# Kernel optimization log

Hardware: AMD Instinct MI355X
Metric: run time of the kernel (lower is better)

Reference implementation:

```python
"""Hybrid post-norm (DeepNorm) diffusion backbone over a flattened latent grid with a context prefix.

Layers alternate token mixers (layer i uses mixer i mod 2), each followed by a SwiGLU FFN:
  mixer 0: 2-D neighbourhood attention (min(8,ROWS) x 16 clamped window, learned per-head 2-D
           relative-position bias) where latent queries also see all context keys in the same softmax;
  mixer 1: multi-scale centred mean pooling (windows 2/4/8/16 on four channel groups, minus the
           token), per-group linear map and per-channel scale; context pooled as its own sequence.
Every sub-layer: x <- LayerNorm(alpha * x + gate * f(x * (1 + scale) + shift)), with (shift, scale, gate)
from SiLU(c) (latent) or SiLU(c_ctx) (context) through the layer's adaLN linear map.

Inputs:  x (BATCH, SEQ, D_MODEL), c (BATCH, D_MODEL), ctx (BATCH, CTX_LEN, D_MODEL), c_ctx (D_MODEL,)
         plus per-layer parameters (see setup_inputs).
Output:  latent stream (BATCH, SEQ, D_MODEL).
"""
import jax, jax.numpy as jnp
from jax import lax
import numpy as np

D_MODEL = 2048
BATCH = 4
SEQ = 4096
DEPTH = 4

CTX_LEN = 256
GRID_W = 64
N_MIXERS = 2
N_HEADS = 16
HEAD_DIM = D_MODEL // N_HEADS
WIN_ROWS = 8
WIN_COLS = 16
Q_COLS = 16
K_COLS = Q_COLS + WIN_COLS
POOL_WINDOWS = (2, 4, 8, 16)
N_POOL_GROUPS = len(POOL_WINDOWS)
POOL_GROUP = D_MODEL // N_POOL_GROUPS
D_FF = -(-8 * D_MODEL // (3 * 256)) * 256
N_ADA = 6
LN_EPS = 1e-5
DN_ALPHA = (2 * DEPTH) ** 0.25
DN_BETA = (8 * DEPTH) ** -0.25
N_NA_LAYERS = len([i for i in range(DEPTH) if i % N_MIXERS == 0])
N_POOL_LAYERS = DEPTH - N_NA_LAYERS


def layer_norm(x, g, b):
    xf = x.astype(jnp.float32)
    mu = xf.mean(-1, keepdims=True)
    var = jnp.square(xf - mu).mean(-1, keepdims=True)
    y = (xf - mu) * lax.rsqrt(var + LN_EPS) * g.astype(jnp.float32) + b.astype(jnp.float32)
    return y.astype(x.dtype)


def ada_params(cond, w, b):
    return jnp.split(jax.nn.silu(cond) @ w + b, N_ADA, axis=-1)


def modulate(x, shift, scale):
    return x * (1 + scale) + shift


def split_heads(t):
    return t.reshape(*t.shape[:-1], N_HEADS, HEAD_DIM)


def neighbourhood_attention(q, k, v, k_ctx, v_ctx, rpb):
    B, L = q.shape[0], q.shape[1]
    rows = L // GRID_W
    kr = min(WIN_ROWS, rows)
    n_cb = GRID_W // Q_COLS
    scale = HEAD_DIM ** -0.5
    q_col = np.arange(GRID_W).reshape(n_cb, Q_COLS)
    win_start = np.clip(q_col - WIN_COLS // 2, 0, GRID_W - WIN_COLS)
    band_start = np.clip(np.arange(n_cb) * Q_COLS - WIN_COLS // 2, 0, GRID_W - K_COLS)
    key_col_np = band_start[:, None] + np.arange(K_COLS)
    kc = key_col_np[:, None, :]
    col_ok = (kc >= win_start[:, :, None]) & (kc < win_start[:, :, None] + WIN_COLS)
    col_ok = jnp.asarray(col_ok)[:, :, None, :]
    dc_idx = jnp.asarray(np.clip(kc - q_col[:, :, None] + WIN_COLS - 1, 0, 2 * WIN_COLS - 2))[:, :, None, :]
    key_col = jnp.asarray(key_col_np)
    qg = q.reshape(B, rows, GRID_W, N_HEADS, HEAD_DIM)
    kg = k.reshape(B, rows, GRID_W, N_HEADS, HEAD_DIM)
    vg = v.reshape(B, rows, GRID_W, N_HEADS, HEAD_DIM)
    n_win = kr * K_COLS

    def row_block(r):
        r0 = jnp.clip(r - kr // 2, 0, rows - kr)
        q_blk = lax.dynamic_index_in_dim(qg, r, axis=1, keepdims=False).reshape(B, n_cb, Q_COLS, N_HEADS, HEAD_DIM)
        k_blk = lax.dynamic_slice_in_dim(kg, r0, kr, axis=1)[:, :, key_col]
        v_blk = lax.dynamic_slice_in_dim(vg, r0, kr, axis=1)[:, :, key_col]
        dr_idx = (r0 + jnp.arange(kr) - r + WIN_ROWS - 1)[None, None, :, None]
        bias = rpb[:, dr_idx, dc_idx]
        s_win = jnp.einsum('bjqhd,brjkhd->bhjqrk', q_blk, k_blk).astype(jnp.float32) * scale
        s_win = jnp.where(col_ok, s_win + bias.astype(jnp.float32), -jnp.inf)
        s_win = s_win.reshape(B, N_HEADS, n_cb, Q_COLS, n_win)
        s_ctx = jnp.einsum('bjqhd,bchd->bhjqc', q_blk, k_ctx).astype(jnp.float32) * scale
        p = jax.nn.softmax(jnp.concatenate([s_win, s_ctx], axis=-1), axis=-1).astype(v.dtype)
        p_win = p[..., :n_win].reshape(B, N_HEADS, n_cb, Q_COLS, kr, K_COLS)
        p_ctx = p[..., n_win:]
        o = (jnp.einsum('bhjqrk,brjkhd->bjqhd', p_win, v_blk)
             + jnp.einsum('bhjqc,bchd->bjqhd', p_ctx, v_ctx))
        return o.reshape(B, GRID_W, D_MODEL)

    o = lax.map(row_block, jnp.arange(rows))
    return jnp.moveaxis(o, 0, 1).reshape(B, L, D_MODEL)


def context_attention(q_ctx, k_ctx, v_ctx):
    B, C = q_ctx.shape[0], q_ctx.shape[1]
    s = jnp.einsum('bqhd,bkhd->bhqk', q_ctx, k_ctx).astype(jnp.float32) * HEAD_DIM ** -0.5
    p = jax.nn.softmax(s, axis=-1).astype(v_ctx.dtype)
    return jnp.einsum('bhqk,bkhd->bqhd', p, v_ctx).reshape(B, C, D_MODEL)


def multiscale_pool(h, w_pool, scale):
    B, L, _ = h.shape
    hf = h.astype(jnp.float32)
    csum = jnp.concatenate([jnp.zeros_like(hf[:, :1]), lax.cumsum(hf, axis=1)], axis=1)
    t = np.arange(L)
    groups = []
    for g, w in enumerate(POOL_WINDOWS):
        lo = np.clip(t - w // 2, 0, L)
        hi = np.clip(t - w // 2 + w, 0, L)
        sl = slice(g * POOL_GROUP, (g + 1) * POOL_GROUP)
        cg = csum[..., sl]
        mean = (cg[:, hi] - cg[:, lo]) / jnp.asarray(hi - lo, dtype=jnp.float32)[:, None]
        groups.append(mean - hf[..., sl])
    pooled = jnp.stack(groups, axis=2).astype(h.dtype)
    y = jnp.einsum('blgc,gcd->blgd', pooled, w_pool).reshape(B, L, D_MODEL)
    return y * scale


def swiglu(h, w_in, w_out):
    gate, up = jnp.split(h @ w_in, 2, axis=-1)
    return (jax.nn.silu(gate) * up) @ w_out


def setup_inputs(seed: int = 0) -> dict:
    key = jax.random.key(seed)
    ks = jax.random.split(key, 20)
    f32 = jnp.float32

    def nrm(k, shape, s):
        return jax.random.normal(k, shape, f32) * s

    v_scale = jnp.concatenate([jnp.ones((2 * D_MODEL,), f32), jnp.full((D_MODEL,), DN_BETA, f32)])
    return {
        "x": nrm(ks[0], (BATCH, SEQ, D_MODEL), 1.0),
        "c": nrm(ks[1], (BATCH, D_MODEL), 1.0),
        "ctx": nrm(ks[2], (BATCH, CTX_LEN, D_MODEL), 1.0),
        "c_ctx": nrm(ks[3], (D_MODEL,), 1.0),
        "ada_w": nrm(ks[4], (DEPTH, D_MODEL, N_ADA * D_MODEL), 0.5 * D_MODEL ** -0.5),
        "ada_b": nrm(ks[5], (DEPTH, N_ADA * D_MODEL), 0.02),
        "ln_mix_g": 1.0 + nrm(ks[6], (DEPTH, D_MODEL), 0.02),
        "ln_mix_b": nrm(ks[7], (DEPTH, D_MODEL), 0.02),
        "ln_ffn_g": 1.0 + nrm(ks[8], (DEPTH, D_MODEL), 0.02),
        "ln_ffn_b": nrm(ks[9], (DEPTH, D_MODEL), 0.02),
        "na_w_qkv": nrm(ks[10], (N_NA_LAYERS, D_MODEL, 3 * D_MODEL), D_MODEL ** -0.5) * v_scale,
        "na_w_o": nrm(ks[11], (N_NA_LAYERS, D_MODEL, D_MODEL), DN_BETA * D_MODEL ** -0.5),
        "na_rpb": nrm(ks[12], (N_NA_LAYERS, N_HEADS, 2 * WIN_ROWS - 1, 2 * WIN_COLS - 1), 0.1),
        "pool_w": nrm(ks[13], (N_POOL_LAYERS, N_POOL_GROUPS, POOL_GROUP, POOL_GROUP), DN_BETA * POOL_GROUP ** -0.5),
        "pool_scale": 1.0 + nrm(ks[14], (N_POOL_LAYERS, D_MODEL), 0.05),
        "ffn_w_in": nrm(ks[15], (DEPTH, D_MODEL, 2 * D_FF), D_MODEL ** -0.5),
        "ffn_w_out": nrm(ks[16], (DEPTH, D_FF, D_MODEL), DN_BETA * D_FF ** -0.5),
    }


def reference(x, c, ctx, c_ctx, ada_w, ada_b, ln_mix_g, ln_mix_b, ln_ffn_g, ln_ffn_b,
              na_w_qkv, na_w_o, na_rpb, pool_w, pool_scale, ffn_w_in, ffn_w_out):
    last_na = max(i for i in range(DEPTH) if i % N_MIXERS == 0)
    xc = ctx
    for i in range(DEPTH):
        use_na = i % N_MIXERS == 0
        j = i // N_MIXERS
        update_ctx = i < last_na
        sh1, sc1, g1, sh2, sc2, g2 = [m[:, None, :] for m in ada_params(c, ada_w[i], ada_b[i])]
        h = modulate(x, sh1, sc1)
        if update_ctx or use_na:
            csh1, csc1, cg1, csh2, csc2, cg2 = ada_params(c_ctx, ada_w[i], ada_b[i])
            hc = modulate(xc, csh1, csc1)
        if use_na:
            w_qkv = na_w_qkv[j]
            q, k, v = [split_heads(t) for t in jnp.split(h @ w_qkv, 3, axis=-1)]
            k_c, v_c = [split_heads(t) for t in jnp.split(hc @ w_qkv[:, D_MODEL:], 2, axis=-1)]
            y = neighbourhood_attention(q, k, v, k_c, v_c, na_rpb[j]) @ na_w_o[j]
            if update_ctx:
                q_c = split_heads(hc @ w_qkv[:, :D_MODEL])
                yc = context_attention(q_c, k_c, v_c) @ na_w_o[j]
        else:
            y = multiscale_pool(h, pool_w[j], pool_scale[j])
            if update_ctx:
                yc = multiscale_pool(hc, pool_w[j], pool_scale[j])
        x = layer_norm(DN_ALPHA * x + g1 * y, ln_mix_g[i], ln_mix_b[i])
        x = layer_norm(DN_ALPHA * x + g2 * swiglu(modulate(x, sh2, sc2), ffn_w_in[i], ffn_w_out[i]),
                       ln_ffn_g[i], ln_ffn_b[i])
        if update_ctx:
            xc = layer_norm(DN_ALPHA * xc + cg1 * yc, ln_mix_g[i], ln_mix_b[i])
            xc = layer_norm(DN_ALPHA * xc + cg2 * swiglu(modulate(xc, csh2, csc2), ffn_w_in[i], ffn_w_out[i]),
                            ln_ffn_g[i], ln_ffn_b[i])
    return x
```

## Files before the change

kernel.hip:

```cpp
#include <hip/hip_runtime.h>
#include <cstdio>
#include <cstdint>

#ifndef MK_ONE_LAUNCH
#define MK_ONE_LAUNCH 1
#endif

namespace pg8 {
#define PG8_LAS __attribute__((address_space(3)))
typedef unsigned short bf16_t;
typedef short bf16x8 __attribute__((ext_vector_type(8)));
typedef float f32x4 __attribute__((ext_vector_type(4)));
typedef unsigned u32x4 __attribute__((ext_vector_type(4)));
constexpr int BM = 256, BK = 64, HALF = 128, HTB = HALF * BK * 2  , STAGE_BYTES = 8 * HTB, NXCD = 8, WGM = 8;

__host__ __device__ __forceinline__ int lds_byte(int r, int c) { const int st = (r >> 4) * 2 + (c >> 5), rr = r & 15, cc = c & 31, ob = rr * 64 + cc * 2; return st * 1024 + (ob ^ (((ob >> 9) & 1) << 5)); }
__host__ __device__ __forceinline__ void stage_rc(int b, int& R, int& C) { const int st = b / 1024, sb = b % 1024, swz = sb ^ (((sb >> 9) & 1) << 5); R = (st >> 1) * 16 + swz / 64; C = (st & 1) * 32 + (swz % 64) / 2; }
__host__ __device__ __forceinline__ int perm32(int rho) { const int n = rho >> 4, i = rho & 15; return 8 * (i >> 2) + 4 * n + (i & 3); }

__device__ __forceinline__ int opaque_v(int v) { asm volatile("" : "+v"(v)); return v; }
struct Unit { int pm, pn; };
struct Gemm { const bf16_t* A; const bf16_t* Bt; int M, N, K, lda, ldb, grp_pn, grp_k; };

struct StaticOrder {
    int nM, nN, nwg, G, c;
    __host__ __device__ void init(int M, int N, int G_, int c_) { nM = M / BM; nN = N / BM; nwg = nM * nN; G = G_; c = c_; }
    __host__ __device__ bool next(int i, Unit& u) const {
        const long L = (long)i * G + c; if (L >= nwg) return false;
        int wgid = (int)L; { const int q = nwg / NXCD, r = nwg % NXCD, xcd = wgid % NXCD, off = wgid / NXCD; wgid = (xcd < r ? xcd * (q + 1) : r * (q + 1) + (xcd - r) * q) + off; }
        const int nig = WGM * nN, gid = wgid / nig, fm = gid * WGM, gsz = (nM - fm) < WGM ? (nM - fm) : WGM;
        u.pm = fm + ((wgid % nig) % gsz); u.pn = (wgid % nig) / gsz; return true;
    }
    __device__ __forceinline__ void a_ready(const Unit&) const {}
    __device__ __forceinline__ void done(const Unit&) const {}
};

__device__ __forceinline__ unsigned cvt_pk_bf16(float lo, float hi) { unsigned r; asm volatile("v_cvt_pk_bf16_f32 %0, %1, %2" : "=v"(r) : "v"(lo), "v"(hi)); return r; }

struct EpiBf16 {
    static constexpr bool PERM = true, AFTER_DRAIN = false;
    bf16_t* O; int ldc;
    __device__ __forceinline__ void operator()(const f32x4 (&acc)[2][2][4][2], const Unit& u, int wr, int wc, int fr, int fq) const {
        const int row0 = u.pm * BM + wr * 64 + fr; const int col0 = u.pn * BM + wc * 32 + 8 * fq;
#pragma unroll
        for (int ai = 0; ai < 2; ++ai)
#pragma unroll
            for (int m = 0; m < 4; ++m) { bf16_t* rowp = O + (size_t)(row0 + ai * HALF + m * 16) * ldc + col0;
#pragma unroll
                for (int bj = 0; bj < 2; ++bj) { const f32x4 v0 = acc[ai][bj][m][0], v1 = acc[ai][bj][m][1];
                    u32x4 w; w.x = cvt_pk_bf16(v0[0], v0[1]); w.y = cvt_pk_bf16(v0[2], v0[3]); w.z = cvt_pk_bf16(v1[0], v1[1]); w.w = cvt_pk_bf16(v1[2], v1[3]);
                    *(u32x4*)(rowp + bj * HALF) = w; } }
    }
};
struct EpiSwiGLU {
    static constexpr bool PERM = true, AFTER_DRAIN = false;
    bf16_t* O; int ldc;
    __device__ __forceinline__ float act(float g, float u) const { return g * u * __builtin_amdgcn_rcpf(1.0f + __builtin_amdgcn_exp2f(g * -1.44269504089f)); }
    __device__ __forceinline__ void operator()(const f32x4 (&acc)[2][2][4][2], const Unit& u, int wr, int wc, int fr, int fq) const {
        const int row0 = u.pm * BM + wr * 64 + fr; const int col0 = u.pn * HALF + wc * 32 + 8 * fq;
#pragma unroll
        for (int ai = 0; ai < 2; ++ai)
#pragma unroll
            for (int m = 0; m < 4; ++m) { bf16_t* rowp = O + (size_t)(row0 + ai * HALF + m * 16) * ldc + col0;
                const f32x4 g0 = acc[ai][0][m][0], g1 = acc[ai][0][m][1], u0 = acc[ai][1][m][0], u1 = acc[ai][1][m][1];
                u32x4 w; w.x = cvt_pk_bf16(act(g0[0], u0[0]), act(g0[1], u0[1])); w.y = cvt_pk_bf16(act(g0[2], u0[2]), act(g0[3], u0[3]));
                w.z = cvt_pk_bf16(act(g1[0], u1[0]), act(g1[1], u1[1])); w.w = cvt_pk_bf16(act(g1[2], u1[2]), act(g1[3], u1[3]));
                *(u32x4*)rowp = w; }
    }
};
struct EpiRes {
    static constexpr bool PERM = false, AFTER_DRAIN = false;
    float* X; float* Xo; int ldx; const float* gate; int gate_stride; const float* colscale; float alpha;
    __device__ __forceinline__ void operator()(const f32x4 (&acc)[2][2][4][2], const Unit& u, int wr, int wc, int fr, int fq) const {
        const int row0 = u.pm * BM + wr * 64 + fr, col0 = u.pn * BM + wc * 32 + 4 * fq;
        const int cond = u.pm < 64 ? (u.pm >> 4) : 4;
        const float* gp = gate + (size_t)cond * gate_stride + col0;
        f32x4 gv[2][2];
#pragma unroll
        for (int bj = 0; bj < 2; ++bj)
#pragma unroll
            for (int n = 0; n < 2; ++n) { gv[bj][n] = *(const f32x4*)(gp + bj * HALF + n * 16); if (colscale) gv[bj][n] = gv[bj][n] * *(const f32x4*)(colscale + col0 + bj * HALF + n * 16); }
#pragma unroll
        for (int ai = 0; ai < 2; ++ai) {
            f32x4 xv[4][2][2];
#pragma unroll
            for (int m = 0; m < 4; ++m) { const float* rowp = X + (size_t)(row0 + ai * HALF + m * 16) * ldx + col0;
#pragma unroll
                for (int bj = 0; bj < 2; ++bj)
#pragma unroll
                    for (int n = 0; n < 2; ++n) xv[m][bj][n] = *(const f32x4*)(rowp + bj * HALF + n * 16); }
#pragma unroll
            for (int m = 0; m < 4; ++m) { float* rowo = Xo + (size_t)(row0 + ai * HALF + m * 16) * ldx + col0;
#pragma unroll
                for (int bj = 0; bj < 2; ++bj)
#pragma unroll
                    for (int n = 0; n < 2; ++n) *(f32x4*)(rowo + bj * HALF + n * 16) = xv[m][bj][n] * alpha + gv[bj][n] * acc[ai][bj][m][n]; }
            asm volatile("" ::: "memory"); }
    }
};

template <class Epi, class Sched, bool ALIGN_EPI = false, bool SP2 = false>
__device__ __forceinline__ void gemm_phase(PG8_LAS unsigned char* lds, const Gemm g, const Sched& S, const Epi& E) {
    const int tid = opaque_v(threadIdx.x), wid = __builtin_amdgcn_readfirstlane(tid >> 6), lane = tid & 63, wr = wid >> 2, wc = wid & 3, fr = lane & 15, fq = lane >> 4;
    const int K = g.K, nt = K / BK;
    unsigned voffA[2], voffB[2];
#pragma unroll
    for (int i = 0; i < 2; ++i) { int R, C; stage_rc(tid * 16 + i * 8192, R, C); const int Rb = Epi::PERM ? ((R & ~31) + perm32(R & 31)) : R;
        voffA[i] = (unsigned)(R * g.lda + C) * 2u; voffB[i] = (unsigned)(Rb * g.ldb + C) * 2u; }
    const size_t kstep = (size_t)(BK * 2);
    const size_t hstepA = (size_t)HALF * g.lda * 2, hstepB = (size_t)HALF * g.ldb * 2;
    const size_t tstepA = 2 * hstepA, tstepB = 2 * hstepB;
    const unsigned ldsw = (unsigned)wid * 1024u;
    const int aoff = lds_byte(wr * 64 + fr, fq * 8), boff = lds_byte(wc * 32 + fr, fq * 8);
#define PG8_SA(b, h) (((b) * 2 + (h)) * HTB)
#define PG8_SB(b, h) ((4 + (b) * 2 + (h)) * HTB)
#define PG8_STAGE(bufoff, gbase, voff) do { _Pragma("unroll") for (int _i = 0; _i < 2; ++_i) \
        __builtin_amdgcn_global_load_lds((const unsigned*)((const char*)(gbase) + (voff)[_i]), (PG8_LAS unsigned*)(lds + (bufoff) + ldsw + _i * 8192), 16, 0, 0); } while (0)
#define PG8_LDA(dst, b, h) do { _Pragma("unroll") for (int m = 0; m < 4; ++m) _Pragma("unroll") for (int k = 0; k < 2; ++k) dst[m][k] = *(const PG8_LAS bf16x8*)(lds + PG8_SA(b, h) + aoff + m * 2048 + k * 1024); } while (0)
#define PG8_LDB(dst, b, h) do { _Pragma("unroll") for (int n = 0; n < 2; ++n) _Pragma("unroll") for (int k = 0; k < 2; ++k) dst[n][k] = *(const PG8_LAS bf16x8*)(lds + PG8_SB(b, h) + boff + n * 2048 + k * 1024); } while (0)
#define PG8_MMA(ai, bj, At, Bt) do { __builtin_amdgcn_s_setprio(1); _Pragma("unroll") for (int m = 0; m < 4; ++m) _Pragma("unroll") for (int n = 0; n < 2; ++n) _Pragma("unroll") for (int k = 0; k < 2; ++k) \
        acc[ai][bj][m][n] = __builtin_amdgcn_mfma_f32_16x16x32_bf16(Bt[n][k], At[m][k], acc[ai][bj][m][n], 0, 0, 0); __builtin_amdgcn_s_setprio(0); } while (0)
#define PG8_WAIT_V(n) asm volatile("s_waitcnt vmcnt(" #n ")" ::: "memory")
#define PG8_WAIT_L(n) asm volatile("s_waitcnt lgkmcnt(" #n ")" ::: "memory")
#define PG8_BAR __builtin_amdgcn_s_barrier()
#define PG8_SCHED __builtin_amdgcn_sched_barrier(0)
#define PG8_AOF(u) ((size_t)(u).pm * tstepA + (g.grp_pn ? (size_t)((u).pn / g.grp_pn) * (size_t)g.grp_k * 2 : (size_t)0))
    Unit cur, nxt; int ui = 0;
    if (!S.next(0, cur)) return;
    f32x4 acc[2][2][4][2];
#pragma unroll
    for (int a = 0; a < 2; ++a)
#pragma unroll
        for (int b = 0; b < 2; ++b)
#pragma unroll
            for (int m = 0; m < 4; ++m)
#pragma unroll
                for (int n = 0; n < 2; ++n) acc[a][b][m][n] = (f32x4){0.f, 0.f, 0.f, 0.f};
    bf16x8 At[4][2], B0[2][2], B1[2][2];
    const char* cA = (const char*)g.A + PG8_AOF(cur); const char* cB = (const char*)g.Bt + (size_t)cur.pn * tstepB;
    S.a_ready(cur);
    if constexpr (SP2) {
        PG8_STAGE(PG8_SB(0, 0), cB, voffB); PG8_STAGE(PG8_SB(0, 1), cB + hstepB, voffB); PG8_STAGE(PG8_SA(0, 0), cA, voffA); PG8_STAGE(PG8_SA(0, 1), cA + hstepA, voffA);
        if (wr == 1) PG8_BAR;
        PG8_WAIT_V(2); PG8_BAR;
        PG8_STAGE(PG8_SB(1, 0), cB + kstep, voffB); PG8_STAGE(PG8_SA(1, 0), cA + kstep, voffA); PG8_STAGE(PG8_SB(1, 1), cB + hstepB + kstep, voffB);
        PG8_WAIT_V(6); PG8_BAR;
    } else {
        PG8_STAGE(PG8_SB(0, 0), cB, voffB); PG8_STAGE(PG8_SA(0, 0), cA, voffA); PG8_STAGE(PG8_SB(0, 1), cB + hstepB, voffB); PG8_STAGE(PG8_SA(0, 1), cA + hstepA, voffA);
        if (wr == 1) PG8_BAR;
        PG8_WAIT_V(4); PG8_BAR;
        PG8_STAGE(PG8_SB(1, 0), cB + kstep, voffB); PG8_STAGE(PG8_SA(1, 0), cA + kstep, voffA); PG8_STAGE(PG8_SB(1, 1), cB + hstepB + kstep, voffB);
        PG8_WAIT_V(6); PG8_BAR;
    }
    for (;;) {
        const bool has_next = S.next(ui + 1, nxt);
        const char* nA = has_next ? (const char*)g.A + PG8_AOF(nxt) : cA; const char* nB = has_next ? (const char*)g.Bt + (size_t)nxt.pn * tstepB : cB;
        for (int t = 0; t < nt; t += 2) {
            const bool last = (t == nt - 2);
            const char* a1 = cA + (size_t)(t + 1) * kstep;
            const char* a2 = last ? nA : cA + (size_t)(t + 2) * kstep; const char* b2 = last ? nB : cB + (size_t)(t + 2) * kstep;
            const char* a3 = a2 + kstep; const char* b3 = b2 + kstep;
            if (last && has_next) S.a_ready(nxt);
            if constexpr (SP2) {
            PG8_LDB(B0, 0, 0); PG8_LDB(B1, 0, 1); PG8_SCHED; PG8_LDA(At, 0, 0); PG8_STAGE(PG8_SA(1, 1), a1 + hstepA, voffA);
            PG8_WAIT_V(8); PG8_WAIT_L(0); PG8_BAR; PG8_MMA(0, 0, At, B0); PG8_MMA(0, 1, At, B1); PG8_BAR; PG8_SCHED;
            PG8_LDA(At, 0, 1); PG8_STAGE(PG8_SB(0, 0), b2, voffB); PG8_STAGE(PG8_SB(0, 1), b2 + hstepB, voffB); PG8_STAGE(PG8_SA(0, 0), a2, voffA);
            PG8_WAIT_V(8); PG8_WAIT_L(0); PG8_BAR; PG8_MMA(1, 0, At, B0); PG8_MMA(1, 1, At, B1); PG8_BAR; PG8_SCHED;
            PG8_LDB(B0, 1, 0); PG8_LDB(B1, 1, 1); PG8_SCHED; PG8_LDA(At, 1, 0); PG8_STAGE(PG8_SA(0, 1), a2 + hstepA, voffA);
            PG8_WAIT_V(8); PG8_WAIT_L(0); PG8_BAR; PG8_MMA(0, 0, At, B0); PG8_MMA(0, 1, At, B1); PG8_BAR; PG8_SCHED;
            PG8_LDA(At, 1, 1); PG8_STAGE(PG8_SB(1, 0), b3, voffB); PG8_STAGE(PG8_SB(1, 1), b3 + hstepB, voffB); PG8_STAGE(PG8_SA(1, 0), a3, voffA);
            PG8_WAIT_V(8); PG8_WAIT_L(0); PG8_BAR; PG8_MMA(1, 0, At, B0); PG8_MMA(1, 1, At, B1); PG8_BAR; PG8_SCHED;
            } else {
            PG8_LDB(B0, 0, 0); PG8_SCHED; PG8_LDA(At, 0, 0); PG8_STAGE(PG8_SA(1, 1), a1 + hstepA, voffA);
            PG8_WAIT_L(8); PG8_BAR; PG8_WAIT_L(0); PG8_MMA(0, 0, At, B0); PG8_BAR; PG8_SCHED;
            PG8_LDB(B1, 0, 1); PG8_STAGE(PG8_SB(0, 0), b2, voffB);
            PG8_BAR; PG8_WAIT_L(0); PG8_MMA(0, 1, At, B1); PG8_BAR;
            PG8_LDA(At, 0, 1); PG8_STAGE(PG8_SA(0, 0), a2, voffA);
            PG8_BAR; PG8_WAIT_L(0); PG8_MMA(1, 0, At, B0); PG8_BAR; PG8_SCHED;
            PG8_STAGE(PG8_SB(0, 1), b2 + hstepB, voffB);
            PG8_WAIT_V(6); PG8_BAR; PG8_MMA(1, 1, At, B1); PG8_BAR;
            PG8_LDB(B0, 1, 0); PG8_SCHED; PG8_LDA(At, 1, 0); PG8_STAGE(PG8_SA(0, 1), a2 + hstepA, voffA);
            PG8_WAIT_L(8); PG8_BAR; PG8_WAIT_L(0); PG8_MMA(0, 0, At, B0); PG8_BAR; PG8_SCHED;
            PG8_LDB(B1, 1, 1); PG8_STAGE(PG8_SB(1, 0), b3, voffB);
            PG8_BAR; PG8_WAIT_L(0); PG8_MMA(0, 1, At, B1); PG8_BAR;
            PG8_LDA(At, 1, 1); PG8_STAGE(PG8_SA(1, 0), a3, voffA);
            PG8_BAR; PG8_WAIT_L(0); PG8_MMA(1, 0, At, B0); PG8_BAR; PG8_SCHED;
            PG8_STAGE(PG8_SB(1, 1), b3 + hstepB, voffB);
            PG8_WAIT_V(6); PG8_BAR; PG8_MMA(1, 1, At, B1); PG8_BAR;
            }
        }
        if constexpr (ALIGN_EPI) { if (wr == 0) PG8_BAR; }
        if constexpr (!Epi::AFTER_DRAIN) { E(acc, cur, wr, wc, fr, fq); S.done(cur); }
        if (!has_next) break;
#pragma unroll
        for (int a = 0; a < 2; ++a)
#pragma unroll
            for (int b = 0; b < 2; ++b)
#pragma unroll
                for (int m = 0; m < 4; ++m)
#pragma unroll
                    for (int n = 0; n < 2; ++n) acc[a][b][m][n] = (f32x4){0.f, 0.f, 0.f, 0.f};
        cur = nxt; cA = nA; cB = nB; ++ui;
        if constexpr (ALIGN_EPI) { if (wr == 1) PG8_BAR; }
    }
    PG8_WAIT_V(0);
    if constexpr (!ALIGN_EPI) { if (wr == 0) PG8_BAR; }
    PG8_BAR;
#undef PG8_AOF
#undef PG8_SA
#undef PG8_SB
#undef PG8_STAGE
#undef PG8_LDA
#undef PG8_LDB
#undef PG8_MMA
#undef PG8_WAIT_V
#undef PG8_WAIT_L
#undef PG8_BAR
#undef PG8_SCHED
}
}

constexpr int NWAVES = 8;
constexpr int D = 2048, BATCH = 4, SEQ = 4096, DEPTH = 4, CTXL = 256, GRIDW = 64, NH = 16, HD = 128;
constexpr int DFF = 5632, NADA = 6;
constexpr int ML = BATCH * SEQ;
constexpr int MC = BATCH * CTXL;
constexpr int MR = ML + MC;
constexpr int NCOND = BATCH + 1;
constexpr int ADAW = NADA * D;
constexpr float LN_EPS = 1e-5f;
constexpr float DN_ALPHA = 1.6817928305074290f;
constexpr float ATT_SCALE = 0.08838834764831845f;
constexpr int KSPLIT = 32;

constexpr size_t MiB = 1u << 20;
constexpr size_t WS_CTL = 0, CTL_ZERO_BYTES = 1 * MiB;
constexpr size_t WS_ADA = 1 * MiB;
constexpr size_t WS_PART = 2 * MiB;
constexpr size_t WS_WQKV = 34 * MiB;
constexpr size_t WS_WO = 82 * MiB;
constexpr size_t WS_WPOOL = 98 * MiB;
constexpr size_t WS_WIN = 102 * MiB;
constexpr size_t WS_WOUT = 278 * MiB;
constexpr size_t WS_X = 366 * MiB;
constexpr size_t WS_H = 502 * MiB;
constexpr size_t WS_QKV = 570 * MiB;
constexpr size_t WS_O = 774 * MiB;
constexpr size_t WS_ACT = 842 * MiB;
constexpr size_t WS_DUMX = 1030 * MiB;
constexpr size_t WS_DUMH = 1166 * MiB;
constexpr size_t WS_END = 1234 * MiB;
constexpr int CW_TMO = 0, CW_CODE = 1;
constexpr int CW_BAR = 4096;

constexpr int RING_OFF = 0, RING_BYTES = 131072;
constexpr int LDSCTL_OFF = RING_BYTES, MISC_OFF = LDSCTL_OFF + 320;
constexpr int LDS_BYTES = 147456;

#define GAS __attribute__((address_space(1)))
#define LAS __attribute__((address_space(3)))
typedef unsigned short bf16;
typedef unsigned v4u __attribute__((ext_vector_type(4)));
typedef unsigned v2u __attribute__((ext_vector_type(2)));
typedef float f32x4 __attribute__((ext_vector_type(4)));
typedef GAS unsigned gu32;
#define RLX_AGENT __ATOMIC_RELAXED, __HIP_MEMORY_SCOPE_AGENT
#define LDS_WAIT() asm volatile("s_waitcnt lgkmcnt(0)" ::: "memory")
#define VM_WAIT() asm volatile("s_waitcnt vmcnt(0)" ::: "memory")
__device__ __forceinline__ unsigned f2bf(float f) { unsigned u = __builtin_bit_cast(unsigned, f); return (u + 0x7fffu + ((u >> 16) & 1u)) >> 16; }
__device__ __forceinline__ unsigned pk2(float lo, float hi) { return f2bf(lo) | (f2bf(hi) << 16); }
__device__ __forceinline__ float bf_lo(unsigned w) { return __builtin_bit_cast(float, w << 16); }
__device__ __forceinline__ float bf_hi(unsigned w) { return __builtin_bit_cast(float, w & 0xffff0000u); }

#define XB_TMO      128
#define XB_XCNT(j)  (256  + 64 * (j))
#define XB_XSUB(j)  (1280 + 64 * (j))
#define XB_XGEN(j)  (2304 + 64 * (j))
#define XB_TOP      3328
#define XB_TOPGEN   3392
#define XCD_BAR_WORDS 3456
#define XB_SPIN_CAP (1u << 18)

__device__ __forceinline__ unsigned xb_ld(unsigned* p)              { return __hip_atomic_load(p, __ATOMIC_RELAXED, __HIP_MEMORY_SCOPE_AGENT); }
__device__ __forceinline__ unsigned xb_add(unsigned* p, unsigned v) { return __hip_atomic_fetch_add(p, v, __ATOMIC_RELAXED, __HIP_MEMORY_SCOPE_AGENT); }
__device__ __forceinline__ unsigned xb_xcc_id() { return (unsigned)__builtin_amdgcn_s_getreg((3 << 11) | 20) & 0xFu; }
#define XB_SPIN(cond, bar) do { unsigned _sp = 0; while (cond) { __builtin_amdgcn_s_sleep(1); \
    if ((++_sp & 255u) == 0u) { if (xb_ld(&(bar)[XB_TMO])) break; if (_sp > XB_SPIN_CAP) { atomicAdd(&(bar)[XB_TMO], 1u); break; } } } } while (0)

struct XcdBarrier { unsigned* bar; unsigned x; volatile LAS unsigned* st; };

__device__ __forceinline__ XcdBarrier xcd_barrier_post(unsigned* bar, volatile LAS unsigned* st) {
    XcdBarrier b; b.bar = bar; b.x = xb_xcc_id(); b.st = st;
    if (threadIdx.x == 0) (void)xb_add(&bar[XB_XCNT(b.x)], 1u);
    return b;
}
__device__ __forceinline__ void xcd_barrier_complete(unsigned* bar, unsigned x, unsigned& nloc, unsigned& nx) {
    const unsigned G = gridDim.x * gridDim.y * gridDim.z;
    unsigned sum, cnt, mine, sp = 0u;
    for (;;) {
        sum = 0u; cnt = 0u; mine = 0u;
#pragma unroll
        for (unsigned j = 0; j < 16; ++j) { const unsigned c = xb_ld(&bar[XB_XCNT(j)]); sum += c; cnt += (c > 0u) ? 1u : 0u; mine = (j == x) ? c : mine; }
        if (sum == G) break;
        __builtin_amdgcn_s_sleep(1);
        if ((++sp & 255u) == 0u) { if (xb_ld(&bar[XB_TMO])) break; if (sp > XB_SPIN_CAP) { atomicAdd(&bar[XB_TMO], 1u); break; } }
    }
    nloc = mine > 0u ? mine : 1u; nx = cnt > 0u ? cnt : 1u;
}
__device__ __forceinline__ void xcd_barrier(const XcdBarrier& b) {
    asm volatile("s_waitcnt vmcnt(0)" ::: "memory");
    __syncthreads();
    if (threadIdx.x == 0) {
        unsigned* bar = b.bar;
        __builtin_amdgcn_s_waitcnt(0);
        unsigned nloc = b.st[0], nx = b.st[1];
        if (nloc == 0u) { xcd_barrier_complete(bar, b.x, nloc, nx); b.st[0] = nloc; b.st[1] = nx; }
        const unsigned old = xb_add(&bar[XB_XSUB(b.x)], 1u);
        const unsigned gen = old / nloc;
        if (old + 1u == (gen + 1u) * nloc) {
            __builtin_amdgcn_fence(__ATOMIC_RELEASE, "agent");
            asm volatile("s_waitcnt vmcnt(0)" ::: "memory");
            const unsigned og = xb_add(&bar[XB_TOP], 1u);
            const unsigned tg = og / nx;
            if (og + 1u == (tg + 1u) * nx) xb_add(&bar[XB_TOPGEN], 1u);
            else XB_SPIN(xb_ld(&bar[XB_TOPGEN]) == tg, bar);
            __builtin_amdgcn_fence(__ATOMIC_ACQUIRE, "agent");
            xb_add(&bar[XB_XGEN(b.x)], 1u);
            asm volatile("s_waitcnt vmcnt(0)" ::: "memory");
        } else {
            XB_SPIN(xb_ld(&bar[XB_XGEN(b.x)]) == gen, bar);
            __builtin_amdgcn_fence(__ATOMIC_ACQUIRE, "agent");
            asm volatile("s_waitcnt vmcnt(0)" ::: "memory");
        }
    }
    __syncthreads();
}

struct Args {
    const float *x, *c, *ctx, *c_ctx, *ada_w, *ada_b, *ln_mix_g, *ln_mix_b, *ln_ffn_g, *ln_ffn_b, *na_w_qkv, *na_w_o, *na_rpb, *pool_w, *pool_scale, *ffn_w_in, *ffn_w_out;
    float* out; unsigned char* ws; int ph_lo, ph_hi;
};
struct Frame {
    LAS unsigned char* lds;
    volatile LAS unsigned* MISC;
    gu32* ctl;
    int tid, lane, wave;
    int vcu, G;
};

__device__ __forceinline__ float wave_sum(float v) {
#pragma unroll
    for (int o = 1; o < 64; o <<= 1) v += __shfl_xor(v, o);
    return v;
}
__device__ __forceinline__ float silu_f(float v) { return v / (1.0f + __expf(-v)); }

__device__ __forceinline__ void transpose_item(const float* W, int N, bf16* WT, int ldt, int drow0, LAS float* scr, int k0, int n0, int lane) {
#pragma unroll 8
    for (int i = 0; i < 32; ++i) { const int kk = 2 * i + (lane >> 5); scr[kk * 33 + (lane & 31)] = W[(size_t)(k0 + kk) * N + n0 + (lane & 31)]; }
    LDS_WAIT(); asm volatile("" ::: "memory");
    const int c = lane & 7;
#pragma unroll
    for (int j = 0; j < 4; ++j) { const int n = (lane >> 3) + 8 * j; const LAS float* s = scr + (8 * c) * 33 + n;
        v4u o; o.x = pk2(s[0 * 33], s[1 * 33]); o.y = pk2(s[2 * 33], s[3 * 33]); o.z = pk2(s[4 * 33], s[5 * 33]); o.w = pk2(s[6 * 33], s[7 * 33]);
        *(GAS v4u*)(WT + (size_t)(drow0 + n) * ldt + k0 + 8 * c) = o; }
    LDS_WAIT(); asm volatile("" ::: "memory");
}

__device__ __forceinline__ void p_convert_weights(Frame F, const Args& a) {
    F.tid = pg8::opaque_v(F.tid); F.lane = F.tid & 63;
    LAS float* scr = (LAS float*)(F.lds + RING_OFF + F.wave * 16384);
    const int gw = F.vcu * NWAVES + F.wave, NGW = F.G * NWAVES;
    unsigned char* ws = a.ws;
    constexpr int I_QKV = (D / 64) * (3 * D / 32), I_O = (D / 64) * (D / 32), I_POOL = (512 / 64) * (512 / 32), I_IN = (D / 64) * (2 * DFF / 32), I_OUT = (DFF / 64) * (D / 32);
    constexpr int T_QKV = 2 * I_QKV, T_O = 2 * I_O, T_POOL = 8 * I_POOL, T_IN = 4 * I_IN, T_OUT = 4 * I_OUT;
    constexpr int NITEMS = T_QKV + T_O + T_POOL + T_IN + T_OUT;
    for (int it = gw; it < NITEMS; it += NGW) {
        int r = it;
        if (r < T_QKV) { const int j = r / I_QKV, q = r % I_QKV, nblk = 3 * D / 32, kb = q / nblk, nb = q % nblk;
            transpose_item(a.na_w_qkv + (size_t)j * D * 3 * D, 3 * D, (bf16*)(ws + WS_WQKV) + (size_t)j * 3 * D * D, D, 32 * nb, scr, 64 * kb, 32 * nb, F.lane); continue; } r -= T_QKV;
        if (r < T_O) { const int j = r / I_O, q = r % I_O, nblk = D / 32, kb = q / nblk, nb = q % nblk;
            transpose_item(a.na_w_o + (size_t)j * D * D, D, (bf16*)(ws + WS_WO) + (size_t)j * D * D, D, 32 * nb, scr, 64 * kb, 32 * nb, F.lane); continue; } r -= T_O;
        if (r < T_POOL) { const int jg = r / I_POOL, q = r % I_POOL, nblk = 512 / 32, kb = q / nblk, nb = q % nblk;
            transpose_item(a.pool_w + (size_t)jg * 512 * 512, 512, (bf16*)(ws + WS_WPOOL) + (size_t)(jg >> 2) * D * 512, 512, (jg & 3) * 512 + 32 * nb, scr, 64 * kb, 32 * nb, F.lane); continue; } r -= T_POOL;
        if (r < T_IN) { const int l = r / I_IN, q = r % I_IN, nblk = 2 * DFF / 32, kb = q / nblk, nb = q % nblk; const int n0 = 32 * nb, bj = n0 / DFF, jj = n0 % DFF;
            transpose_item(a.ffn_w_in + (size_t)l * D * 2 * DFF, 2 * DFF, (bf16*)(ws + WS_WIN) + (size_t)l * 2 * DFF * D, D, 256 * (jj / 128) + 128 * bj + (jj % 128), scr, 64 * kb, n0, F.lane); continue; } r -= T_IN;
        { const int l = r / I_OUT, q = r % I_OUT, nblk = D / 32, kb = q / nblk, nb = q % nblk;
            transpose_item(a.ffn_w_out + (size_t)l * DFF * D, D, (bf16*)(ws + WS_WOUT) + (size_t)l * D * DFF, DFF, 32 * nb, scr, 64 * kb, 32 * nb, F.lane); }
    }
}
__device__ __forceinline__ void p_copy_x(Frame F, const Args& a) {
    F.tid = pg8::opaque_v(F.tid); F.lane = F.tid & 63;
    float* X = (float*)(a.ws + WS_X);
    const size_t n4l = (size_t)ML * D / 4, n4c = (size_t)MC * D / 4, stride = (size_t)F.G * 512;
    const f32x4* s0 = (const f32x4*)a.x; const f32x4* s1 = (const f32x4*)a.ctx; f32x4* d = (f32x4*)X;
    for (size_t i = (size_t)F.vcu * 512 + F.tid; i < n4l + n4c; i += stride) d[i] = i < n4l ? s0[i] : s1[i - n4l];
}
__device__ __forceinline__ void p_ada_partial(Frame F, const Args& a) {
    F.tid = pg8::opaque_v(F.tid); F.lane = F.tid & 63;
    LAS float* sc = (LAS float*)(F.lds + RING_OFF);
    float* PART = (float*)(a.ws + WS_PART);
    constexpr int NCC = ADAW / 2048, NITEMS = DEPTH * NCC * KSPLIT;
    for (int it = F.vcu; it < NITEMS; it += F.G) {
        const int kc = it % KSPLIT, cc = (it / KSPLIT) % NCC, l = it / (KSPLIT * NCC);
        __syncthreads();
        if (F.tid < NCOND * 64) { const int i = F.tid >> 6, k = kc * 64 + (F.tid & 63); const float v = i < BATCH ? a.c[i * D + k] : a.c_ctx[k]; sc[F.tid] = silu_f(v); }
        __syncthreads();
        const float* wp = a.ada_w + ((size_t)l * D + kc * 64) * ADAW + cc * 2048 + 4 * F.tid;
        f32x4 acc[NCOND];
#pragma unroll
        for (int i = 0; i < NCOND; ++i) acc[i] = (f32x4){0.f, 0.f, 0.f, 0.f};
#pragma unroll 8
        for (int k = 0; k < 64; ++k) { const f32x4 w = *(const f32x4*)(wp + (size_t)k * ADAW);
#pragma unroll
            for (int i = 0; i < NCOND; ++i) acc[i] += w * sc[i * 64 + k]; }
#pragma unroll
        for (int i = 0; i < NCOND; ++i) *(f32x4*)(PART + (((size_t)kc * DEPTH + l) * NCOND + i) * ADAW + cc * 2048 + 4 * F.tid) = acc[i];
    }
}
__device__ __forceinline__ void p_ada_reduce(Frame F, const Args& a) {
    F.tid = pg8::opaque_v(F.tid); F.lane = F.tid & 63;
    const float* PART = (const float*)(a.ws + WS_PART); float* ADA = (float*)(a.ws + WS_ADA);
    constexpr int N4 = DEPTH * NCOND * ADAW / 4;
    for (int i = F.vcu * 512 + F.tid; i < N4; i += F.G * 512) {
        const int col4 = i % (ADAW / 4), l = i / (NCOND * ADAW / 4);
        f32x4 s = *(const f32x4*)(a.ada_b + (size_t)l * ADAW + 4 * col4);
        for (int kc = 0; kc < KSPLIT; ++kc) s += *(const f32x4*)(PART + (size_t)kc * DEPTH * NCOND * ADAW + 4 * (size_t)i);
        *(f32x4*)(ADA + 4 * (size_t)i) = s;
    }
}
__device__ __forceinline__ void p_modulate(Frame F, const Args& a, int nrows, const float* ada_l, int sh_off, int sc_off) {
    F.tid = pg8::opaque_v(F.tid); F.lane = F.tid & 63;
    const float* X = (const float*)(a.ws + WS_X); bf16* H = (bf16*)(a.ws + WS_H);
    const int gw = F.vcu * NWAVES + F.wave, NGW = F.G * NWAVES;
    for (int r = gw; r < nrows; r += NGW) {
        const int cond = r < ML ? r / SEQ : BATCH; const float* ap = ada_l + (size_t)cond * ADAW;
#pragma unroll
        for (int j = 0; j < 8; ++j) { const int col = 4 * F.lane + 256 * j; const f32x4 v = *(const f32x4*)(X + (size_t)r * D + col), sh = *(const f32x4*)(ap + sh_off + col), sc = *(const f32x4*)(ap + sc_off + col);
            const f32x4 h = v * (sc + 1.0f) + sh; v2u o; o.x = pk2(h[0], h[1]); o.y = pk2(h[2], h[3]); *(v2u*)(H + (size_t)r * D + col) = o; }
    }
}
__device__ __forceinline__ void p_layernorm(Frame F, const Args& a, int nrows, const float* g, const float* b, float* outp, bf16* H, const float* ada_n, int sh_off, int sc_off) {
    F.tid = pg8::opaque_v(F.tid); F.lane = F.tid & 63;
    const float* X = (const float*)(a.ws + WS_X);
    const int gw = F.vcu * NWAVES + F.wave, NGW = F.G * NWAVES;
    const int per = (nrows + NGW - 1) / NGW; const int r_lo = gw * per; int r_hi = r_lo + per; r_hi = r_hi > nrows ? nrows : r_hi;
    if (r_lo >= r_hi) return;
    f32x4 gv[8], bv[8], hg[8], hb[8];
#pragma unroll
    for (int j = 0; j < 8; ++j) { const int col = 4 * F.lane + 256 * j; gv[j] = *(const f32x4*)(g + col); bv[j] = *(const f32x4*)(b + col); hg[j] = gv[j]; hb[j] = bv[j]; }
    int cond_cur = -1;
    f32x4 nx[8];
#pragma unroll
    for (int j = 0; j < 8; ++j) nx[j] = *(const f32x4*)(X + (size_t)r_lo * D + 4 * F.lane + 256 * j);
    for (int r = r_lo; r < r_hi; ++r) {
        f32x4 v[8]; float s = 0.f;
#pragma unroll
        for (int j = 0; j < 8; ++j) { v[j] = nx[j]; s += (v[j][0] + v[j][1]) + (v[j][2] + v[j][3]); }
        if (r + 1 < r_hi) {
#pragma unroll
            for (int j = 0; j < 8; ++j) nx[j] = *(const f32x4*)(X + (size_t)(r + 1) * D + 4 * F.lane + 256 * j); }
        const int cond = r < ML ? r / SEQ : BATCH;
        if (ada_n && cond != cond_cur) { cond_cur = cond; const float* ap = ada_n + (size_t)cond * ADAW;
#pragma unroll
            for (int j = 0; j < 8; ++j) { const int col = 4 * F.lane + 256 * j; const f32x4 sc1 = *(const f32x4*)(ap + sc_off + col) + 1.0f, sh = *(const f32x4*)(ap + sh_off + col); hg[j] = gv[j] * sc1; hb[j] = bv[j] * sc1 + sh; } }
        const float mean = wave_sum(s) * (1.f / D); float s2 = 0.f;
#pragma unroll
        for (int j = 0; j < 8; ++j) { v[j] = v[j] - mean; s2 += (v[j][0] * v[j][0] + v[j][1] * v[j][1]) + (v[j][2] * v[j][2] + v[j][3] * v[j][3]); }
        const float rstd = 1.f / sqrtf(wave_sum(s2) * (1.f / D) + LN_EPS);
#pragma unroll
        for (int j = 0; j < 8; ++j) { const int col = 4 * F.lane + 256 * j; const f32x4 yh = v[j] * rstd;
            *(f32x4*)(outp + (size_t)r * D + col) = yh * gv[j] + bv[j];
            if (ada_n) { const f32x4 h = yh * hg[j] + hb[j]; v2u o; o.x = pk2(h[0], h[1]); o.y = pk2(h[2], h[3]); *(v2u*)(H + (size_t)r * D + col) = o; } }
    }
}
__device__ __forceinline__ void p_pool(Frame F, const Args& a, int nrows, const float* ada_l) {
    F.tid = pg8::opaque_v(F.tid); F.lane = F.tid & 63;
    const float* X = (const float*)(a.ws + WS_X); bf16* P = (bf16*)(a.ws + WS_O);
    const int gw = F.vcu * NWAVES + F.wave, NGW = F.G * NWAVES;
    constexpr int RUN = 32;
    const int nitems = (nrows / RUN) * 8;
    for (int it = gw; it < nitems; it += NGW) {
        const int cs = it & 7, r0 = (it >> 3) * RUN;
        int base, t0, L, cond;
        if (r0 < ML) { cond = r0 / SEQ; base = cond * SEQ; t0 = r0 - base; L = SEQ; } else { const int q = r0 - ML; cond = BATCH; base = ML + (q / CTXL) * CTXL; t0 = q % CTXL; L = CTXL; }
        const int col = cs * 256 + 4 * F.lane; const int w = 2 << (cs >> 1), hw = w >> 1;
        const f32x4 sc1 = *(const f32x4*)(ada_l + (size_t)cond * ADAW + D + col) + 1.0f;
        const float* xb = X + (size_t)base * D + col;
        int lo = t0 - hw, hi = lo + w; lo = lo < 0 ? 0 : lo; hi = hi > L ? L : hi;
        f32x4 s = (f32x4){0.f, 0.f, 0.f, 0.f};
        for (int tt = lo; tt < hi; ++tt) s += *(const f32x4*)(xb + (size_t)tt * D);
#pragma unroll 4
        for (int i = 0; i < RUN; ++i) { const int t = t0 + i;
            int l2 = t - hw, h2 = l2 + w; const int lo_c = l2 < 0 ? 0 : l2, hi_c = h2 > L ? L : h2;
            const f32x4 xv = *(const f32x4*)(xb + (size_t)t * D);
            const f32x4 p = (s * (1.0f / (float)(hi_c - lo_c)) - xv) * sc1;
            v2u o; o.x = pk2(p[0], p[1]); o.y = pk2(p[2], p[3]); *(v2u*)(P + (size_t)(base + t) * D + col) = o;
            if (h2 < L) s += *(const f32x4*)(xb + (size_t)h2 * D);
            if (l2 >= 0) s -= *(const f32x4*)(xb + (size_t)l2 * D);
        }
    }
}
#define ATT_CHUNK(KEYPTR_EXPR, VALID_EXPR, BIAS_EXPR) do { \
    float s_[4]; v4u kk_[4][4]; \
    _Pragma("unroll") for (int e = 0; e < 4; ++e) { const bf16* kp_ = (KEYPTR_EXPR); _Pragma("unroll") for (int i = 0; i < 4; ++i) kk_[e][i] = *(const v4u*)(kp_ + 8 * i); } \
    _Pragma("unroll") for (int e = 0; e < 4; ++e) { float d_ = 0.f; \
        _Pragma("unroll") for (int i = 0; i < 4; ++i) { const v4u w_ = kk_[e][i]; \
            d_ += qf[8 * i + 0] * bf_lo(w_.x) + qf[8 * i + 1] * bf_hi(w_.x) + qf[8 * i + 2] * bf_lo(w_.y) + qf[8 * i + 3] * bf_hi(w_.y) \
                + qf[8 * i + 4] * bf_lo(w_.z) + qf[8 * i + 5] * bf_hi(w_.z) + qf[8 * i + 6] * bf_lo(w_.w) + qf[8 * i + 7] * bf_hi(w_.w); } \
        d_ += __shfl_xor(d_, 1); d_ += __shfl_xor(d_, 2); \
        s_[e] = (VALID_EXPR) ? d_ + (BIAS_EXPR) : -1e30f; } \
    const float cm_ = fmaxf(fmaxf(s_[0], s_[1]), fmaxf(s_[2], s_[3])); const float mn_ = fmaxf(m, cm_); const float rs_ = __expf(m - mn_); m = mn_; l *= rs_; \
    _Pragma("unroll") for (int i = 0; i < 32; ++i) acc[i] *= rs_; \
    _Pragma("unroll") for (int e = 0; e < 4; ++e) { const float p_ = (s_[e] > -1e29f) ? __expf(s_[e] - m) : 0.f; l += p_; const bf16* vp_ = (KEYPTR_EXPR) + D; \
        _Pragma("unroll") for (int i = 0; i < 4; ++i) { const v4u w_ = *(const v4u*)(vp_ + 8 * i); \
            acc[8 * i + 0] += p_ * bf_lo(w_.x); acc[8 * i + 1] += p_ * bf_hi(w_.x); acc[8 * i + 2] += p_ * bf_lo(w_.y); acc[8 * i + 3] += p_ * bf_hi(w_.y); \
            acc[8 * i + 4] += p_ * bf_lo(w_.z); acc[8 * i + 5] += p_ * bf_hi(w_.z); acc[8 * i + 6] += p_ * bf_lo(w_.w); acc[8 * i + 7] += p_ * bf_hi(w_.w); } } \
} while (0)

__device__ __forceinline__ void p_attention_valu(Frame F, const Args& a, const float* rpb, bool ctx_queries) {
    F.tid = pg8::opaque_v(F.tid); F.lane = F.tid & 63;
    const bf16* QKV = (const bf16*)(a.ws + WS_QKV); bf16* O = (bf16*)(a.ws + WS_O);
    const int gw = F.vcu * NWAVES + F.wave, NGW = F.G * NWAVES;
    const int q = F.lane >> 2, ds = F.lane & 3;
    constexpr int N_LAT = BATCH * 64 * 4 * NH, N_CTX = BATCH * (CTXL / 16) * NH;
    const int ntot = N_LAT + (ctx_queries ? N_CTX : 0);
    for (int u = gw; u < ntot; u += NGW) {
        const bool lat = u < N_LAT; int b, h, qrow, r = 0, j = 0, r0 = 0;
        if (lat) { h = u & 15; int t = u >> 4; j = t & 3; t >>= 2; r = t & 63; b = t >> 6; qrow = b * SEQ + r * GRIDW + j * 16 + q; r0 = r - 4; r0 = r0 < 0 ? 0 : (r0 > 56 ? 56 : r0); }
        else { int t = u - N_LAT; h = t & 15; t >>= 4; const int qb = t & 15; b = t >> 4; qrow = ML + b * CTXL + qb * 16 + q; }
        float qf[32], acc[32];
        { const bf16* qp = QKV + (size_t)qrow * (3 * D) + h * HD + ds * 32;
#pragma unroll
          for (int i = 0; i < 4; ++i) { const v4u w = *(const v4u*)(qp + 8 * i);
              qf[8 * i + 0] = bf_lo(w.x) * ATT_SCALE; qf[8 * i + 1] = bf_hi(w.x) * ATT_SCALE; qf[8 * i + 2] = bf_lo(w.y) * ATT_SCALE; qf[8 * i + 3] = bf_hi(w.y) * ATT_SCALE;
              qf[8 * i + 4] = bf_lo(w.z) * ATT_SCALE; qf[8 * i + 5] = bf_hi(w.z) * ATT_SCALE; qf[8 * i + 6] = bf_lo(w.w) * ATT_SCALE; qf[8 * i + 7] = bf_hi(w.w) * ATT_SCALE; } }
#pragma unroll
        for (int i = 0; i < 32; ++i) acc[i] = 0.f;
        float m = -1e30f, l = 0.f;
        const bf16* kc_base = QKV + (size_t)(ML + b * CTXL) * (3 * D) + D + h * HD + ds * 32;
        for (int k0 = 0; k0 < CTXL; k0 += 4) { ATT_CHUNK(kc_base + (size_t)(k0 + e) * (3 * D), true, 0.f); }
        if (lat) {
            const int qcol = j * 16 + q; int wst = qcol - 8; wst = wst < 0 ? 0 : (wst > 48 ? 48 : wst);
            int bs = j * 16 - 8; bs = bs < 0 ? 0 : (bs > 32 ? 32 : bs);
            const float* rp = rpb + (size_t)h * 15 * 31;
            for (int i = 0; i < 8; ++i) {
                const bf16* krow = QKV + (size_t)(b * SEQ + (r0 + i) * GRIDW + bs) * (3 * D) + D + h * HD + ds * 32;
                const float* rpi = rp + (r0 + i - r + 7) * 31;
                for (int c4 = 0; c4 < 32; c4 += 4) {
#define ATT_KC (bs + c4 + e)
#define ATT_DC (ATT_KC - qcol + 15)
                    ATT_CHUNK(krow + (size_t)(c4 + e) * (3 * D), (ATT_KC >= wst && ATT_KC < wst + 16), rpi[ATT_DC < 0 ? 0 : (ATT_DC > 30 ? 30 : ATT_DC)]);
#undef ATT_KC
#undef ATT_DC
                }
            }
        }
        const float inv = 1.0f / l;
        bf16* op = O + (size_t)qrow * D + h * HD + ds * 32;
#pragma unroll
        for (int i = 0; i < 4; ++i) { v4u w; w.x = pk2(acc[8 * i + 0] * inv, acc[8 * i + 1] * inv); w.y = pk2(acc[8 * i + 2] * inv, acc[8 * i + 3] * inv);
            w.z = pk2(acc[8 * i + 4] * inv, acc[8 * i + 5] * inv); w.w = pk2(acc[8 * i + 6] * inv, acc[8 * i + 7] * inv); *(v4u*)(op + 8 * i) = w; }
    }
}

typedef short att_s4 __attribute__((ext_vector_type(4)));
typedef short att_s8 __attribute__((ext_vector_type(8)));
constexpr int ATT_TAB_OFF = 65536;
__device__ __forceinline__ void p_attention_mfma(Frame F, const Args& a, const float* rpb, bool ctx_queries) {
    F.tid = pg8::opaque_v(F.tid); F.lane = F.tid & 63;
    const bf16* QKV = (const bf16*)(a.ws + WS_QKV); bf16* O = (bf16*)(a.ws + WS_O);
    LAS unsigned char* lds = F.lds + RING_OFF;
    LAS float* tab = (LAS float*)(lds + ATT_TAB_OFF);
    const int tid = F.tid, lane = F.lane, wave = F.wave, i16 = lane & 15, g = lane >> 4;
    constexpr int NU_LAT = BATCH * NH * 32, NU_CTX = BATCH * NH * 2;
    constexpr float L2E = 1.44269504089f, C1 = ATT_SCALE * L2E;
    const int nu = NU_LAT + (ctx_queries ? NU_CTX : 0);
    const int ch = tid & 15, key0 = tid >> 4;
    const int kw = key0 * 256 + ((ch ^ (key0 & 15)) * 16), vw = 16384 + key0 * 256 + (((ch >> 1) ^ (key0 & 7)) * 32) + (ch & 1) * 16;
    for (int u = F.vcu; u < nu; u += F.G) {
        const bool lat = u < NU_LAT;
        int b, h, qrow, r_w = 0, j = 0, kr_lo = 0, nlat = 0;
        if (lat) { const int rp = u & 31; h = (u >> 5) & 15; b = u >> 9; r_w = 2 * rp + (wave >> 2); j = wave & 3; qrow = b * SEQ + r_w * GRIDW + j * 16 + i16;
            int lo = 2 * rp - 4; lo = lo < 0 ? 0 : (lo > 56 ? 56 : lo); int hi = 2 * rp - 3; hi = hi < 0 ? 0 : (hi > 56 ? 56 : hi); kr_lo = lo; nlat = hi + 8 - lo; }
        else { const int t = u - NU_LAT; h = (t >> 1) & 15; b = t >> 5; qrow = ML + b * CTXL + (t & 1) * 128 + wave * 16 + i16; }
        int r0w = r_w - 4; r0w = r0w < 0 ? 0 : (r0w > 56 ? 56 : r0w);
        const int ntiles = nlat + CTXL / 64;
        const size_t hoff = (size_t)h * HD + ch * 8;
        __syncthreads();
        if (lat && tid < 15 * 31) tab[tid] = rpb[(size_t)h * 15 * 31 + tid] * L2E;
        att_s8 qf[4];
        { const bf16* qp = QKV + (size_t)qrow * (3 * D) + h * HD + 8 * g;
#pragma unroll
          for (int st = 0; st < 4; ++st) qf[st] = *(const att_s8*)(qp + 32 * st); }
        f32x4 o[8];
#pragma unroll
        for (int dt = 0; dt < 8; ++dt) o[dt] = (f32x4){0.f, 0.f, 0.f, 0.f};
        float m = -1e30f, lsum = 0.f;
        const int qcol = j * 16 + i16; int wst = qcol - 8; wst = wst < 0 ? 0 : (wst > 48 ? 48 : wst);
        int bs = j * 16 - 8; bs = bs < 0 ? 0 : (bs > 32 ? 32 : bs);
        const int rel = bs + 4 * g - wst, dcb = bs + 4 * g - qcol + 15;
        v4u stg[4];
#define ATT_ROW0(t) ((t) < nlat ? (size_t)(b * SEQ + (kr_lo + (t)) * GRIDW) : (size_t)(ML + b * CTXL + ((t) - nlat) * 64))
#define ATT_LOAD(t) do { const bf16* src_ = QKV + (ATT_ROW0(t) + key0) * (3 * D) + D + hoff; \
            stg[0] = *(const v4u*)src_; stg[1] = *(const v4u*)(src_ + (size_t)32 * 3 * D); stg[2] = *(const v4u*)(src_ + D); stg[3] = *(const v4u*)(src_ + (size_t)32 * 3 * D + D); } while (0)
#define ATT_WRITE(buf) do { LAS unsigned char* d_ = lds + (buf) * 32768; *(LAS v4u*)(d_ + kw) = stg[0]; *(LAS v4u*)(d_ + kw + 8192) = stg[1]; *(LAS v4u*)(d_ + vw) = stg[2]; *(LAS v4u*)(d_ + vw + 8192) = stg[3]; } while (0)
        ATT_LOAD(0); ATT_WRITE(0);
        __syncthreads();
        for (int t = 0; t < ntiles; ++t) {
            if (t + 1 < ntiles) ATT_LOAD(t + 1);
            const bool tl = t < nlat; const int kr = kr_lo + t;
            const bool active = !tl || (kr >= r0w && kr <= r0w + 7);
            if (active) {
                LAS unsigned char* kb = lds + (t & 1) * 32768;
                const int nst = tl ? 1 : 2;
                for (int st = 0; st < nst; ++st) {
                    const int koff = tl ? bs : 32 * st;
                    f32x4 s0 = (f32x4){0.f, 0.f, 0.f, 0.f}, s1 = (f32x4){0.f, 0.f, 0.f, 0.f};
                    { const int key = koff + i16, sw = key & 15; LAS unsigned char* kp = kb + key * 256;
#pragma unroll
                      for (int sp = 0; sp < 4; ++sp) { const int off = ((4 * sp + g) ^ sw) * 16;
                          const att_s8 k0 = *(LAS att_s8*)(kp + off), k1 = *(LAS att_s8*)(kp + 4096 + off);
                          s0 = __builtin_amdgcn_mfma_f32_16x16x32_bf16(k0, qf[sp], s0, 0, 0, 0); s1 = __builtin_amdgcn_mfma_f32_16x16x32_bf16(k1, qf[sp], s1, 0, 0, 0); } }
                    float tv[8]; float tmax = -1e30f;
                    if (tl) { LAS float* tr = tab + (kr - r_w + 7) * 31;
#pragma unroll
                        for (int e = 0; e < 8; ++e) { const int x = (e >> 2) * 16 + (e & 3); const bool valid = (unsigned)(rel + x) < 16u; int dc = dcb + x; dc = dc < 0 ? 0 : (dc > 30 ? 30 : dc);
                            const float sv = (e < 4 ? s0[e & 3] : s1[e & 3]) * C1 + tr[dc]; tv[e] = valid ? sv : -1e30f; tmax = fmaxf(tmax, tv[e]); } }
                    else {
#pragma unroll
                        for (int e = 0; e < 8; ++e) { tv[e] = (e < 4 ? s0[e & 3] : s1[e & 3]) * C1; tmax = fmaxf(tmax, tv[e]); } }
                    tmax = fmaxf(tmax, __shfl_xor(tmax, 16)); tmax = fmaxf(tmax, __shfl_xor(tmax, 32));
                    const float mn = fmaxf(m, tmax);
                    if (!__all(mn == m)) { const float al = __builtin_amdgcn_exp2f(m - mn); lsum *= al;
#pragma unroll
                        for (int dt = 0; dt < 8; ++dt) o[dt] = o[dt] * al; }
                    m = mn;
                    float p[8];
#pragma unroll
                    for (int e = 0; e < 8; ++e) { p[e] = tv[e] > -1e29f ? __builtin_amdgcn_exp2f(tv[e] - m) : 0.f; lsum += p[e]; }
                    union { att_s8 v; unsigned w[4]; } pf;
                    pf.w[0] = pg8::cvt_pk_bf16(p[0], p[1]); pf.w[1] = pg8::cvt_pk_bf16(p[2], p[3]); pf.w[2] = pg8::cvt_pk_bf16(p[4], p[5]); pf.w[3] = pg8::cvt_pk_bf16(p[6], p[7]);
                    { const int swv = 4 * (g & 1) + (i16 >> 2); LAS unsigned char* vp = kb + 16384 + (koff + 4 * g + (i16 >> 2)) * 256 + (i16 & 3) * 8;
#pragma unroll
                      for (int dt = 0; dt < 8; ++dt) { const int off = (dt ^ swv) * 32;
                          const att_s4 va = __builtin_amdgcn_ds_read_tr16_b64_v4i16((LAS att_s4*)(vp + off)), vb = __builtin_amdgcn_ds_read_tr16_b64_v4i16((LAS att_s4*)(vp + 4096 + off));
                          const att_s8 vf = __builtin_shufflevector(va, vb, 0, 1, 2, 3, 4, 5, 6, 7);
                          o[dt] = __builtin_amdgcn_mfma_f32_16x16x32_bf16(vf, pf.v, o[dt], 0, 0, 0); } }
                }
            }
            if (t + 1 < ntiles) ATT_WRITE((t + 1) & 1);
            __syncthreads();
        }
#undef ATT_ROW0
#undef ATT_LOAD
#undef ATT_WRITE
        lsum += __shfl_xor(lsum, 16); lsum += __shfl_xor(lsum, 32);
        const float inv = 1.0f / lsum;
        bf16* op = O + (size_t)qrow * D + h * HD + 4 * g;
#pragma unroll
        for (int dt = 0; dt < 8; ++dt) { v2u w; w.x = pg8::cvt_pk_bf16(o[dt][0] * inv, o[dt][1] * inv); w.y = pg8::cvt_pk_bf16(o[dt][2] * inv, o[dt][3] * inv); *(v2u*)(op + 16 * dt) = w; }
    }
    __syncthreads();
}

constexpr int NPHASE = 3 + 7 * DEPTH;
__global__ void __launch_bounds__(NWAVES * 64, 2) fwd(Args args) {
    extern __shared__ __attribute__((aligned(16))) unsigned char lds[];
    Frame F;
    F.lds = (LAS unsigned char*)lds;
    F.MISC = (volatile LAS unsigned*)(F.lds + MISC_OFF);
    F.tid = threadIdx.x; F.lane = F.tid & 63; F.wave = __builtin_amdgcn_readfirstlane(F.tid >> 6);
    F.G = gridDim.x; { const int bx = blockIdx.x; F.vcu = (F.G % 8 == 0) ? (bx % 8) * (F.G / 8) + bx / 8 : bx; }
    unsigned char* ws = args.ws;
    F.ctl = (gu32*)(ws + WS_CTL);
    for (int u = F.tid; u < (LDS_BYTES - LDSCTL_OFF) / 4; u += NWAVES * 64) ((LAS unsigned*)(F.lds + LDSCTL_OFF))[u] = 0u;
    __syncthreads();
    const int lo = args.ph_lo, hi = args.ph_hi;
    const bool multi = (hi - lo) > 1;
    XcdBarrier bar; bar.bar = (unsigned*)(F.ctl + CW_BAR); bar.x = 0; bar.st = nullptr;
    if (multi) bar = xcd_barrier_post((unsigned*)(F.ctl + CW_BAR), F.MISC + 8);
#define IN(k) (lo <= (k) && (k) < hi)
#define SEAM(k) do { if (IN((k) + 1)) xcd_barrier(bar); } while (0)

    float* const X = (float*)(ws + WS_X);
    const float* const ADA = (const float*)(ws + WS_ADA);
    bf16* const H = (bf16*)(ws + WS_H);

#ifndef PROBE_ID
#define PROBE_ID 0
#endif
#define NREP(id) ((PROBE_ID) == (id) ? 2 : 1)
    float* const XDUM = (float*)(ws + WS_DUMX); bf16* const HDUM = (bf16*)(ws + WS_DUMH);
    if (IN(0)) { for (int rep = 0; rep < NREP(1); ++rep) { p_ada_partial(F, args); __syncthreads(); p_convert_weights(F, args); p_copy_x(F, args); } SEAM(0); }
    if (IN(1)) { p_ada_reduce(F, args); SEAM(1); }
    if (IN(2)) { p_modulate(F, args, MR, ADA, 0, D); SEAM(2); }

    for (int l = 0; l < DEPTH; ++l) {
        const int pb = 3 + 7 * l;
        const bool use_na = (l & 1) == 0; const int j = l >> 1;
        const int rows = l < 2 ? MR : ML;
        const float* ada_l = ADA + (size_t)l * NCOND * ADAW;
        if (use_na) {
            if (IN(pb + 0)) {
                for (int rep = 0; rep < NREP(2); ++rep) {
                pg8::Gemm g{H, (const bf16*)(ws + WS_WQKV) + (size_t)j * 3 * D * D, MR, 3 * D, D, D, D, 0, 0}; pg8::StaticOrder S; S.init(MR, 3 * D, F.G, (int)blockIdx.x);
                pg8::EpiBf16 E{(bf16*)(ws + WS_QKV), 3 * D};
                pg8::gemm_phase<pg8::EpiBf16, pg8::StaticOrder, true, true>(F.lds + RING_OFF, g, S, E); }
                SEAM(pb + 0);
            }
            if (IN(pb + 1)) { for (int rep = 0; rep < NREP(3); ++rep) p_attention_mfma(F, args, args.na_rpb + (size_t)j * NH * 15 * 31, l == 0); SEAM(pb + 1); }
        } else {
            if (IN(pb + 0)) { for (int rep = 0; rep < NREP(4); ++rep) p_pool(F, args, rows, ada_l); SEAM(pb + 0); }
        }
        if (IN(pb + 2)) {
            for (int rep = 0; rep < NREP(5); ++rep) {
            pg8::Gemm g; pg8::EpiRes E{X, rep == NREP(5) - 1 ? X : XDUM, D, ada_l + 2 * D, ADAW, nullptr, DN_ALPHA};
            if (use_na) g = pg8::Gemm{(const bf16*)(ws + WS_O), (const bf16*)(ws + WS_WO) + (size_t)j * D * D, rows, D, D, D, D, 0, 0};
            else { g = pg8::Gemm{(const bf16*)(ws + WS_O), (const bf16*)(ws + WS_WPOOL) + (size_t)j * D * 512, rows, D, 512, D, 512, 2, 512}; E.colscale = args.pool_scale + (size_t)j * D; }
            pg8::StaticOrder S; S.init(rows, D, F.G, (int)blockIdx.x);
            pg8::gemm_phase<pg8::EpiRes, pg8::StaticOrder, true, true>(F.lds + RING_OFF, g, S, E); }
            SEAM(pb + 2);
        }
        if (IN(pb + 3)) { for (int rep = 0; rep < NREP(6); ++rep) { const bool fin = rep == NREP(6) - 1;
            p_layernorm(F, args, rows, args.ln_mix_g + (size_t)l * D, args.ln_mix_b + (size_t)l * D, fin ? X : XDUM, fin ? H : HDUM, ada_l, 3 * D, 4 * D); } SEAM(pb + 3); }
        if (IN(pb + 4)) {
            for (int rep = 0; rep < NREP(7); ++rep) {
            pg8::Gemm g{H, (const bf16*)(ws + WS_WIN) + (size_t)l * 2 * DFF * D, rows, 2 * DFF, D, D, D, 0, 0}; pg8::StaticOrder S; S.init(rows, 2 * DFF, F.G, (int)blockIdx.x);
            pg8::EpiSwiGLU E{(bf16*)(ws + WS_ACT), DFF};
            pg8::gemm_phase<pg8::EpiSwiGLU, pg8::StaticOrder, true, true>(F.lds + RING_OFF, g, S, E); }
            SEAM(pb + 4);
        }
        if (IN(pb + 5)) {
            for (int rep = 0; rep < NREP(8); ++rep) {
            pg8::Gemm g{(const bf16*)(ws + WS_ACT), (const bf16*)(ws + WS_WOUT) + (size_t)l * D * DFF, rows, D, DFF, DFF, DFF, 0, 0}; pg8::StaticOrder S; S.init(rows, D, F.G, (int)blockIdx.x);
            pg8::EpiRes E{X, rep == NREP(8) - 1 ? X : XDUM, D, ada_l + 5 * D, ADAW, nullptr, DN_ALPHA};
            pg8::gemm_phase<pg8::EpiRes, pg8::StaticOrder, true, true>(F.lds + RING_OFF, g, S, E); }
            SEAM(pb + 5);
        }
        if (IN(pb + 6)) {
            const bool last = (l == DEPTH - 1);
            const int nrows = l < 2 ? MR : ML;
            for (int rep = 0; rep < NREP(6); ++rep) { const bool fin = rep == NREP(6) - 1;
            p_layernorm(F, args, nrows, args.ln_ffn_g + (size_t)l * D, args.ln_ffn_b + (size_t)l * D, fin ? (last ? args.out : X) : XDUM, fin ? H : HDUM, last ? nullptr : ada_l + (size_t)NCOND * ADAW, 0, D); }
            if (!last) SEAM(pb + 6);
        }
    }
#undef IN
#undef SEAM
}

extern "C" void kernel_launch(void* const* d_in, const int* in_sizes, int n_in, void* d_out, int out_size, void* d_ws, size_t ws_size, hipStream_t stream) {
    static int grid = 0;
    if (grid == 0) {
        if (n_in != 17 || out_size != ML * D || ws_size < WS_END) { fprintf(stderr, "kernel_launch: unexpected shapes (n_in %d, out %d, ws %zu); nothing launched\n", n_in, out_size, ws_size); grid = -1; return; }
        int dev = 0, cus = 0, per_cu = 0;
        if (hipGetDevice(&dev) != hipSuccess || hipDeviceGetAttribute(&cus, hipDeviceAttributeMultiprocessorCount, dev) != hipSuccess) { grid = -1; return; }
        if (hipFuncSetAttribute((const void*)fwd, hipFuncAttributeMaxDynamicSharedMemorySize, LDS_BYTES) != hipSuccess) { fprintf(stderr, "kernel_launch: hipFuncSetAttribute failed\n"); grid = -1; return; }
        if (hipOccupancyMaxActiveBlocksPerMultiprocessor(&per_cu, (const void*)fwd, NWAVES * 64, LDS_BYTES) != hipSuccess || per_cu < 1)
            fprintf(stderr, "kernel_launch: note: occupancy query reports %d workgroups per CU\n", per_cu);
        (void)hipGetLastError();
        grid = cus;
    }
    if (grid < 0) return;
    if (hipMemsetAsync((char*)d_ws + WS_CTL, 0, CTL_ZERO_BYTES, stream) != hipSuccess) { fprintf(stderr, "kernel_launch: memset failed\n"); return; }
    Args a{};
    a.x = (const float*)d_in[0]; a.c = (const float*)d_in[1]; a.ctx = (const float*)d_in[2]; a.c_ctx = (const float*)d_in[3]; a.ada_w = (const float*)d_in[4]; a.ada_b = (const float*)d_in[5];
    a.ln_mix_g = (const float*)d_in[6]; a.ln_mix_b = (const float*)d_in[7]; a.ln_ffn_g = (const float*)d_in[8]; a.ln_ffn_b = (const float*)d_in[9];
    a.na_w_qkv = (const float*)d_in[10]; a.na_w_o = (const float*)d_in[11]; a.na_rpb = (const float*)d_in[12]; a.pool_w = (const float*)d_in[13]; a.pool_scale = (const float*)d_in[14];
    a.ffn_w_in = (const float*)d_in[15]; a.ffn_w_out = (const float*)d_in[16];
    a.out = (float*)d_out; a.ws = (unsigned char*)d_ws;
#if MK_ONE_LAUNCH
    a.ph_lo = 0; a.ph_hi = NPHASE;
    hipLaunchKernelGGL(fwd, dim3(grid), dim3(NWAVES * 64), LDS_BYTES, stream, a);
#else
    for (int p = 0; p < NPHASE; ++p) {
        const int l = (p - 3) / 7, s = (p - 3) % 7;
        if (p >= 3 && (l & 1) == 1 && s == 1) continue;
        a.ph_lo = p; a.ph_hi = p + 1;
        hipLaunchKernelGGL(fwd, dim3(grid), dim3(NWAVES * 64), LDS_BYTES, stream, a);
    }
#endif
    const hipError_t le = hipPeekAtLastError();
    if (le != hipSuccess) fprintf(stderr, "kernel_launch: launch failed: %s\n", hipGetErrorName(le));
}
```

Before: 6.744 ms.

## Split-K the context rows of residual GEMMs and fold partials into LayerNorm

The context-row tiles of the mixer output projection and the FFN down projection are removed from the main residual GEMM. They are now computed as a 4-way split-K GEMM that writes fp32 partial sums, so the small context tail keeps more workgroups busy and no longer forms a tail wave. The LayerNorm phase sums the four partials, applies the DeepNorm residual with the context gate, and now also takes its gamma/beta/adaLN constants from LDS, with a fixed row partition that gives the context rows to extra waves. Scalar-register hints (opaque_s) are added throughout. The cost is extra workspace traffic for the partials, plus added syncthreads and assumptions about divisible row counts.

```diff
diff --git a/kernel.hip b/kernel.hip
--- a/kernel.hip
+++ b/kernel.hip
@@ -19,7 +19,8 @@
 __host__ __device__ __forceinline__ int perm32(int rho) { const int n = rho >> 4, i = rho & 15; return 8 * (i >> 2) + 4 * n + (i & 3); }
 
 __device__ __forceinline__ int opaque_v(int v) { asm volatile("" : "+v"(v)); return v; }
-struct Unit { int pm, pn; };
+__device__ __forceinline__ int opaque_s(int v) { asm volatile("" : "+s"(v)); return v; }
+struct Unit { int pm, pn, ks; };
 struct Gemm { const bf16_t* A; const bf16_t* Bt; int M, N, K, lda, ldb, grp_pn, grp_k; };
 
 struct StaticOrder {
@@ -29,8 +30,16 @@
         const long L = (long)i * G + c; if (L >= nwg) return false;
         int wgid = (int)L; { const int q = nwg / NXCD, r = nwg % NXCD, xcd = wgid % NXCD, off = wgid / NXCD; wgid = (xcd < r ? xcd * (q + 1) : r * (q + 1) + (xcd - r) * q) + off; }
         const int nig = WGM * nN, gid = wgid / nig, fm = gid * WGM, gsz = (nM - fm) < WGM ? (nM - fm) : WGM;
-        u.pm = fm + ((wgid % nig) % gsz); u.pn = (wgid % nig) / gsz; return true;
-    }
+        u.pm = fm + ((wgid % nig) % gsz); u.pn = (wgid % nig) / gsz; u.ks = 0; return true;
+    }
+    __device__ __forceinline__ void a_ready(const Unit&) const {}
+    __device__ __forceinline__ void done(const Unit&) const {}
+};
+
+struct SplitOrder {
+    int pm0, nN, nsplit, nunits, G, c;
+    __host__ __device__ void init(int pm0_, int nM, int nN_, int nsplit_, int G_, int c_) { pm0 = pm0_; nN = nN_; nsplit = nsplit_; nunits = nM * nN_ * nsplit_; G = G_; c = c_; }
+    __host__ __device__ bool next(int i, Unit& u) const { const long L = (long)i * G + c; if (L >= nunits) return false; const int l = (int)L, tile = l / nsplit; u.ks = l % nsplit; u.pn = tile % nN; u.pm = pm0 + tile / nN; return true; }
     __device__ __forceinline__ void a_ready(const Unit&) const {}
     __device__ __forceinline__ void done(const Unit&) const {}
 };
@@ -96,6 +105,22 @@
 #pragma unroll
                     for (int n = 0; n < 2; ++n) *(f32x4*)(rowo + bj * HALF + n * 16) = xv[m][bj][n] * alpha + gv[bj][n] * acc[ai][bj][m][n]; }
             asm volatile("" ::: "memory"); }
+    }
+};
+
+struct EpiPart {
+    static constexpr bool PERM = false, AFTER_DRAIN = false;
+    float* P; int ldp, pm_base; size_t slice_stride;
+    __device__ __forceinline__ void operator()(const f32x4 (&acc)[2][2][4][2], const Unit& u, int wr, int wc, int fr, int fq) const {
+        const int row0 = (u.pm - pm_base) * BM + wr * 64 + fr, col0 = u.pn * BM + wc * 32 + 4 * fq; float* base = P + (size_t)u.ks * slice_stride;
+#pragma unroll
+        for (int ai = 0; ai < 2; ++ai)
+#pragma unroll
+            for (int m = 0; m < 4; ++m) { float* rowp = base + (size_t)(row0 + ai * HALF + m * 16) * ldp + col0;
+#pragma unroll
+                for (int bj = 0; bj < 2; ++bj)
+#pragma unroll
+                    for (int n = 0; n < 2; ++n) *(f32x4*)(rowp + bj * HALF + n * 16) = acc[ai][bj][m][n]; }
     }
 };
 
@@ -124,7 +149,8 @@
 #define PG8_WAIT_L(n) asm volatile("s_waitcnt lgkmcnt(" #n ")" ::: "memory")
 #define PG8_BAR __builtin_amdgcn_s_barrier()
 #define PG8_SCHED __builtin_amdgcn_sched_barrier(0)
-#define PG8_AOF(u) ((size_t)(u).pm * tstepA + (g.grp_pn ? (size_t)((u).pn / g.grp_pn) * (size_t)g.grp_k * 2 : (size_t)0))
+#define PG8_AOF(u) ((size_t)(u).pm * tstepA + (size_t)(u).ks * (size_t)K * 2 + (g.grp_pn ? (size_t)((u).pn / g.grp_pn) * (size_t)g.grp_k * 2 : (size_t)0))
+#define PG8_BOF(u) ((size_t)(u).pn * tstepB + (size_t)(u).ks * (size_t)K * 2)
     Unit cur, nxt; int ui = 0;
     if (!S.next(0, cur)) return;
     f32x4 acc[2][2][4][2];
@@ -137,7 +163,7 @@
 #pragma unroll
                 for (int n = 0; n < 2; ++n) acc[a][b][m][n] = (f32x4){0.f, 0.f, 0.f, 0.f};
     bf16x8 At[4][2], B0[2][2], B1[2][2];
-    const char* cA = (const char*)g.A + PG8_AOF(cur); const char* cB = (const char*)g.Bt + (size_t)cur.pn * tstepB;
+    const char* cA = (const char*)g.A + PG8_AOF(cur); const char* cB = (const char*)g.Bt + PG8_BOF(cur);
     S.a_ready(cur);
     if constexpr (SP2) {
         PG8_STAGE(PG8_SB(0, 0), cB, voffB); PG8_STAGE(PG8_SB(0, 1), cB + hstepB, voffB); PG8_STAGE(PG8_SA(0, 0), cA, voffA); PG8_STAGE(PG8_SA(0, 1), cA + hstepA, voffA);
@@ -154,7 +180,7 @@
     }
     for (;;) {
         const bool has_next = S.next(ui + 1, nxt);
-        const char* nA = has_next ? (const char*)g.A + PG8_AOF(nxt) : cA; const char* nB = has_next ? (const char*)g.Bt + (size_t)nxt.pn * tstepB : cB;
+        const char* nA = has_next ? (const char*)g.A + PG8_AOF(nxt) : cA; const char* nB = has_next ? (const char*)g.Bt + PG8_BOF(nxt) : cB;
         for (int t = 0; t < nt; t += 2) {
             const bool last = (t == nt - 2);
             const char* a1 = cA + (size_t)(t + 1) * kstep;
@@ -207,6 +233,7 @@
     if constexpr (!ALIGN_EPI) { if (wr == 0) PG8_BAR; }
     PG8_BAR;
 #undef PG8_AOF
+#undef PG8_BOF
 #undef PG8_SA
 #undef PG8_SB
 #undef PG8_STAGE
@@ -368,7 +395,7 @@
 }
 
 __device__ __forceinline__ void p_convert_weights(Frame F, const Args& a) {
-    F.tid = pg8::opaque_v(F.tid); F.lane = F.tid & 63;
+    F.tid = pg8::opaque_v(F.tid); F.lane = F.tid & 63; F.wave = pg8::opaque_s(F.wave); F.vcu = pg8::opaque_s(F.vcu); F.G = pg8::opaque_s(F.G);
     LAS float* scr = (LAS float*)(F.lds + RING_OFF + F.wave * 16384);
     const int gw = F.vcu * NWAVES + F.wave, NGW = F.G * NWAVES;
     unsigned char* ws = a.ws;
@@ -390,14 +417,14 @@
     }
 }
 __device__ __forceinline__ void p_copy_x(Frame F, const Args& a) {
-    F.tid = pg8::opaque_v(F.tid); F.lane = F.tid & 63;
+    F.tid = pg8::opaque_v(F.tid); F.lane = F.tid & 63; F.wave = pg8::opaque_s(F.wave); F.vcu = pg8::opaque_s(F.vcu); F.G = pg8::opaque_s(F.G);
     float* X = (float*)(a.ws + WS_X);
     const size_t n4l = (size_t)ML * D / 4, n4c = (size_t)MC * D / 4, stride = (size_t)F.G * 512;
     const f32x4* s0 = (const f32x4*)a.x; const f32x4* s1 = (const f32x4*)a.ctx; f32x4* d = (f32x4*)X;
     for (size_t i = (size_t)F.vcu * 512 + F.tid; i < n4l + n4c; i += stride) d[i] = i < n4l ? s0[i] : s1[i - n4l];
 }
 __device__ __forceinline__ void p_ada_partial(Frame F, const Args& a) {
-    F.tid = pg8::opaque_v(F.tid); F.lane = F.tid & 63;
+    F.tid = pg8::opaque_v(F.tid); F.lane = F.tid & 63; F.wave = pg8::opaque_s(F.wave); F.vcu = pg8::opaque_s(F.vcu); F.G = pg8::opaque_s(F.G);
     LAS float* sc = (LAS float*)(F.lds + RING_OFF);
     float* PART = (float*)(a.ws + WS_PART);
     constexpr int NCC = ADAW / 2048, NITEMS = DEPTH * NCC * KSPLIT;
@@ -419,7 +446,7 @@
     }
 }
 __device__ __forceinline__ void p_ada_reduce(Frame F, const Args& a) {
-    F.tid = pg8::opaque_v(F.tid); F.lane = F.tid & 63;
+    F.tid = pg8::opaque_v(F.tid); F.lane = F.tid & 63; F.wave = pg8::opaque_s(F.wave); F.vcu = pg8::opaque_s(F.vcu); F.G = pg8::opaque_s(F.G);
     const float* PART = (const float*)(a.ws + WS_PART); float* ADA = (float*)(a.ws + WS_ADA);
     constexpr int N4 = DEPTH * NCOND * ADAW / 4;
     for (int i = F.vcu * 512 + F.tid; i < N4; i += F.G * 512) {
@@ -430,7 +457,7 @@
     }
 }
 __device__ __forceinline__ void p_modulate(Frame F, const Args& a, int nrows, const float* ada_l, int sh_off, int sc_off) {
-    F.tid = pg8::opaque_v(F.tid); F.lane = F.tid & 63;
+    F.tid = pg8::opaque_v(F.tid); F.lane = F.tid & 63; F.wave = pg8::opaque_s(F.wave); F.vcu = pg8::opaque_s(F.vcu); F.G = pg8::opaque_s(F.G);
     const float* X = (const float*)(a.ws + WS_X); bf16* H = (bf16*)(a.ws + WS_H);
     const int gw = F.vcu * NWAVES + F.wave, NGW = F.G * NWAVES;
     for (int r = gw; r < nrows; r += NGW) {
@@ -440,42 +467,55 @@
             const f32x4 h = v * (sc + 1.0f) + sh; v2u o; o.x = pk2(h[0], h[1]); o.y = pk2(h[2], h[3]); *(v2u*)(H + (size_t)r * D + col) = o; }
     }
 }
-__device__ __forceinline__ void p_layernorm(Frame F, const Args& a, int nrows, const float* g, const float* b, float* outp, bf16* H, const float* ada_n, int sh_off, int sc_off) {
-    F.tid = pg8::opaque_v(F.tid); F.lane = F.tid & 63;
+__device__ __forceinline__ void p_layernorm(Frame F, const Args& a, int nrows, const float* g, const float* b, float* outp, bf16* H, const float* ada_n, int sh_off, int sc_off, const float* part, const float* gate_c) {
+    F.tid = pg8::opaque_v(F.tid); F.lane = F.tid & 63; F.wave = pg8::opaque_s(F.wave); F.vcu = pg8::opaque_s(F.vcu); F.G = pg8::opaque_s(F.G);
     const float* X = (const float*)(a.ws + WS_X);
+    LAS float* LG = (LAS float*)(F.lds + RING_OFF); LAS float* LB = LG + D; LAS float* LH = LG + 2 * D;
+    __syncthreads();
+    for (int c = F.tid; c < D; c += NWAVES * 64) { const float gg = g[c], bb = b[c]; LG[c] = gg; LB[c] = bb;
+        if (ada_n) {
+#pragma unroll
+            for (int cd = 0; cd < NCOND; ++cd) { const float sc1 = ada_n[(size_t)cd * ADAW + sc_off + c] + 1.0f, sh = ada_n[(size_t)cd * ADAW + sh_off + c]; LH[(cd * 2 + 0) * D + c] = gg * sc1; LH[(cd * 2 + 1) * D + c] = bb * sc1 + sh; } } }
+    __syncthreads();
     const int gw = F.vcu * NWAVES + F.wave, NGW = F.G * NWAVES;
-    const int per = (nrows + NGW - 1) / NGW; const int r_lo = gw * per; int r_hi = r_lo + per; r_hi = r_hi > nrows ? nrows : r_hi;
-    if (r_lo >= r_hi) return;
-    f32x4 gv[8], bv[8], hg[8], hb[8];
-#pragma unroll
-    for (int j = 0; j < 8; ++j) { const int col = 4 * F.lane + 256 * j; gv[j] = *(const f32x4*)(g + col); bv[j] = *(const f32x4*)(b + col); hg[j] = gv[j]; hb[j] = bv[j]; }
-    int cond_cur = -1;
+    const int per = ML / NGW;
+    const int r_lo = gw * per; int nk = per; int extra = -1;
+    if (nrows > ML && (gw & 1) == 0 && (gw >> 1) < MC) { extra = ML + (gw >> 1); ++nk; }
+    if (NGW * per == ML) {
     f32x4 nx[8];
 #pragma unroll
     for (int j = 0; j < 8; ++j) nx[j] = *(const f32x4*)(X + (size_t)r_lo * D + 4 * F.lane + 256 * j);
-    for (int r = r_lo; r < r_hi; ++r) {
-        f32x4 v[8]; float s = 0.f;
-#pragma unroll
-        for (int j = 0; j < 8; ++j) { v[j] = nx[j]; s += (v[j][0] + v[j][1]) + (v[j][2] + v[j][3]); }
-        if (r + 1 < r_hi) {
-#pragma unroll
-            for (int j = 0; j < 8; ++j) nx[j] = *(const f32x4*)(X + (size_t)(r + 1) * D + 4 * F.lane + 256 * j); }
+    for (int k = 0; k < nk; ++k) {
+        const int r = k < per ? r_lo + k : extra;
+        f32x4 v[8];
+#pragma unroll
+        for (int j = 0; j < 8; ++j) v[j] = nx[j];
+        if (k + 1 < nk) { const int rn = k + 1 < per ? r_lo + k + 1 : extra;
+#pragma unroll
+            for (int j = 0; j < 8; ++j) nx[j] = *(const f32x4*)(X + (size_t)rn * D + 4 * F.lane + 256 * j); }
+        if (part && r >= ML) { const float* pp = part + (size_t)(r - ML) * D + 4 * F.lane;
+#pragma unroll
+            for (int j = 0; j < 8; ++j) { const f32x4 ps = (*(const f32x4*)(pp + 256 * j) + *(const f32x4*)(pp + (size_t)MC * D + 256 * j)) + (*(const f32x4*)(pp + (size_t)2 * MC * D + 256 * j) + *(const f32x4*)(pp + (size_t)3 * MC * D + 256 * j));
+                v[j] = v[j] * DN_ALPHA + *(const f32x4*)(gate_c + 4 * F.lane + 256 * j) * ps; } }
+        float s = 0.f;
+#pragma unroll
+        for (int j = 0; j < 8; ++j) s += (v[j][0] + v[j][1]) + (v[j][2] + v[j][3]);
         const int cond = r < ML ? r / SEQ : BATCH;
-        if (ada_n && cond != cond_cur) { cond_cur = cond; const float* ap = ada_n + (size_t)cond * ADAW;
-#pragma unroll
-            for (int j = 0; j < 8; ++j) { const int col = 4 * F.lane + 256 * j; const f32x4 sc1 = *(const f32x4*)(ap + sc_off + col) + 1.0f, sh = *(const f32x4*)(ap + sh_off + col); hg[j] = gv[j] * sc1; hb[j] = bv[j] * sc1 + sh; } }
         const float mean = wave_sum(s) * (1.f / D); float s2 = 0.f;
 #pragma unroll
         for (int j = 0; j < 8; ++j) { v[j] = v[j] - mean; s2 += (v[j][0] * v[j][0] + v[j][1] * v[j][1]) + (v[j][2] * v[j][2] + v[j][3] * v[j][3]); }
         const float rstd = 1.f / sqrtf(wave_sum(s2) * (1.f / D) + LN_EPS);
+        const LAS float* hgp = LH + (size_t)(cond * 2) * D + 4 * F.lane;
 #pragma unroll
         for (int j = 0; j < 8; ++j) { const int col = 4 * F.lane + 256 * j; const f32x4 yh = v[j] * rstd;
-            *(f32x4*)(outp + (size_t)r * D + col) = yh * gv[j] + bv[j];
-            if (ada_n) { const f32x4 h = yh * hg[j] + hb[j]; v2u o; o.x = pk2(h[0], h[1]); o.y = pk2(h[2], h[3]); *(v2u*)(H + (size_t)r * D + col) = o; } }
-    }
+            *(f32x4*)(outp + (size_t)r * D + col) = yh * *(const LAS f32x4*)(LG + col) + *(const LAS f32x4*)(LB + col);
+            if (ada_n) { const f32x4 h = yh * *(const LAS f32x4*)(hgp + 256 * j) + *(const LAS f32x4*)(hgp + D + 256 * j);
+                v2u o; o.x = pg8::cvt_pk_bf16(h[0], h[1]); o.y = pg8::cvt_pk_bf16(h[2], h[3]); *(v2u*)(H + (size_t)r * D + col) = o; } }
+    } }
+    __syncthreads();
 }
 __device__ __forceinline__ void p_pool(Frame F, const Args& a, int nrows, const float* ada_l) {
-    F.tid = pg8::opaque_v(F.tid); F.lane = F.tid & 63;
+    F.tid = pg8::opaque_v(F.tid); F.lane = F.tid & 63; F.wave = pg8::opaque_s(F.wave); F.vcu = pg8::opaque_s(F.vcu); F.G = pg8::opaque_s(F.G);
     const float* X = (const float*)(a.ws + WS_X); bf16* P = (bf16*)(a.ws + WS_O);
     const int gw = F.vcu * NWAVES + F.wave, NGW = F.G * NWAVES;
     constexpr int RUN = 32;
@@ -519,7 +559,7 @@
 } while (0)
 
 __device__ __forceinline__ void p_attention_valu(Frame F, const Args& a, const float* rpb, bool ctx_queries) {
-    F.tid = pg8::opaque_v(F.tid); F.lane = F.tid & 63;
+    F.tid = pg8::opaque_v(F.tid); F.lane = F.tid & 63; F.wave = pg8::opaque_s(F.wave); F.vcu = pg8::opaque_s(F.vcu); F.G = pg8::opaque_s(F.G);
     const bf16* QKV = (const bf16*)(a.ws + WS_QKV); bf16* O = (bf16*)(a.ws + WS_O);
     const int gw = F.vcu * NWAVES + F.wave, NGW = F.G * NWAVES;
     const int q = F.lane >> 2, ds = F.lane & 3;
@@ -568,7 +608,7 @@
 typedef short att_s8 __attribute__((ext_vector_type(8)));
 constexpr int ATT_TAB_OFF = 65536;
 __device__ __forceinline__ void p_attention_mfma(Frame F, const Args& a, const float* rpb, bool ctx_queries) {
-    F.tid = pg8::opaque_v(F.tid); F.lane = F.tid & 63;
+    F.tid = pg8::opaque_v(F.tid); F.lane = F.tid & 63; F.wave = pg8::opaque_s(F.wave); F.vcu = pg8::opaque_s(F.vcu); F.G = pg8::opaque_s(F.G);
     const bf16* QKV = (const bf16*)(a.ws + WS_QKV); bf16* O = (bf16*)(a.ws + WS_O);
     LAS unsigned char* lds = F.lds + RING_OFF;
     LAS float* tab = (LAS float*)(lds + ATT_TAB_OFF);
@@ -704,7 +744,7 @@
         if (use_na) {
             if (IN(pb + 0)) {
                 for (int rep = 0; rep < NREP(2); ++rep) {
-                pg8::Gemm g{H, (const bf16*)(ws + WS_WQKV) + (size_t)j * 3 * D * D, MR, 3 * D, D, D, D, 0, 0}; pg8::StaticOrder S; S.init(MR, 3 * D, F.G, (int)blockIdx.x);
+                pg8::Gemm g{H, (const bf16*)(ws + WS_WQKV) + (size_t)j * 3 * D * D, MR, 3 * D, D, D, D, 0, 0}; pg8::StaticOrder S; S.init(MR, 3 * D, pg8::opaque_s(F.G), pg8::opaque_s((int)blockIdx.x));
                 pg8::EpiBf16 E{(bf16*)(ws + WS_QKV), 3 * D};
                 pg8::gemm_phase<pg8::EpiBf16, pg8::StaticOrder, true, true>(F.lds + RING_OFF, g, S, E); }
                 SEAM(pb + 0);
@@ -713,36 +753,50 @@
         } else {
             if (IN(pb + 0)) { for (int rep = 0; rep < NREP(4); ++rep) p_pool(F, args, rows, ada_l); SEAM(pb + 0); }
         }
+        float* const PARTC = (float*)(ws + WS_PART);
+        const bool ctx_split_mix = (l == 0);
+        const bool ctx_split_ffn = (l < 2);
+        const float* gate_ctx = ada_l + (size_t)BATCH * ADAW;
         if (IN(pb + 2)) {
             for (int rep = 0; rep < NREP(5); ++rep) {
+            const int mrows = use_na ? ML : rows;
             pg8::Gemm g; pg8::EpiRes E{X, rep == NREP(5) - 1 ? X : XDUM, D, ada_l + 2 * D, ADAW, nullptr, DN_ALPHA};
-            if (use_na) g = pg8::Gemm{(const bf16*)(ws + WS_O), (const bf16*)(ws + WS_WO) + (size_t)j * D * D, rows, D, D, D, D, 0, 0};
-            else { g = pg8::Gemm{(const bf16*)(ws + WS_O), (const bf16*)(ws + WS_WPOOL) + (size_t)j * D * 512, rows, D, 512, D, 512, 2, 512}; E.colscale = args.pool_scale + (size_t)j * D; }
-            pg8::StaticOrder S; S.init(rows, D, F.G, (int)blockIdx.x);
-            pg8::gemm_phase<pg8::EpiRes, pg8::StaticOrder, true, true>(F.lds + RING_OFF, g, S, E); }
+            if (use_na) g = pg8::Gemm{(const bf16*)(ws + WS_O), (const bf16*)(ws + WS_WO) + (size_t)j * D * D, mrows, D, D, D, D, 0, 0};
+            else { g = pg8::Gemm{(const bf16*)(ws + WS_O), (const bf16*)(ws + WS_WPOOL) + (size_t)j * D * 512, mrows, D, 512, D, 512, 2, 512}; E.colscale = args.pool_scale + (size_t)j * D; }
+            pg8::StaticOrder S; S.init(mrows, D, pg8::opaque_s(F.G), pg8::opaque_s((int)blockIdx.x));
+            pg8::gemm_phase<pg8::EpiRes, pg8::StaticOrder, true, true>(F.lds + RING_OFF, g, S, E);
+            if (ctx_split_mix) {
+                pg8::Gemm gc{(const bf16*)(ws + WS_O), (const bf16*)(ws + WS_WO) + (size_t)j * D * D, MR, D, D / 4, D, D, 0, 0}; pg8::SplitOrder Sc; Sc.init(ML / 256, MC / 256, D / 256, 4, pg8::opaque_s(F.G), pg8::opaque_s((int)blockIdx.x));
+                pg8::EpiPart Ec{PARTC, D, ML / 256, (size_t)MC * D};
+                pg8::gemm_phase<pg8::EpiPart, pg8::SplitOrder, true, true>(F.lds + RING_OFF, gc, Sc, Ec); } }
             SEAM(pb + 2);
         }
         if (IN(pb + 3)) { for (int rep = 0; rep < NREP(6); ++rep) { const bool fin = rep == NREP(6) - 1;
-            p_layernorm(F, args, rows, args.ln_mix_g + (size_t)l * D, args.ln_mix_b + (size_t)l * D, fin ? X : XDUM, fin ? H : HDUM, ada_l, 3 * D, 4 * D); } SEAM(pb + 3); }
+            p_layernorm(F, args, rows, args.ln_mix_g + (size_t)l * D, args.ln_mix_b + (size_t)l * D, fin ? X : XDUM, fin ? H : HDUM, ada_l, 3 * D, 4 * D, ctx_split_mix ? PARTC : nullptr, gate_ctx + 2 * D); } SEAM(pb + 3); }
         if (IN(pb + 4)) {
             for (int rep = 0; rep < NREP(7); ++rep) {
-            pg8::Gemm g{H, (const bf16*)(ws + WS_WIN) + (size_t)l * 2 * DFF * D, rows, 2 * DFF, D, D, D, 0, 0}; pg8::StaticOrder S; S.init(rows, 2 * DFF, F.G, (int)blockIdx.x);
+            pg8::Gemm g{H, (const bf16*)(ws + WS_WIN) + (size_t)l * 2 * DFF * D, rows, 2 * DFF, D, D, D, 0, 0}; pg8::StaticOrder S; S.init(rows, 2 * DFF, pg8::opaque_s(F.G), pg8::opaque_s((int)blockIdx.x));
             pg8::EpiSwiGLU E{(bf16*)(ws + WS_ACT), DFF};
             pg8::gemm_phase<pg8::EpiSwiGLU, pg8::StaticOrder, true, true>(F.lds + RING_OFF, g, S, E); }
             SEAM(pb + 4);
         }
         if (IN(pb + 5)) {
             for (int rep = 0; rep < NREP(8); ++rep) {
-            pg8::Gemm g{(const bf16*)(ws + WS_ACT), (const bf16*)(ws + WS_WOUT) + (size_t)l * D * DFF, rows, D, DFF, DFF, DFF, 0, 0}; pg8::StaticOrder S; S.init(rows, D, F.G, (int)blockIdx.x);
+            pg8::Gemm g{(const bf16*)(ws + WS_ACT), (const bf16*)(ws + WS_WOUT) + (size_t)l * D * DFF, ML, D, DFF, DFF, DFF, 0, 0}; pg8::StaticOrder S; S.init(ML, D, pg8::opaque_s(F.G), pg8::opaque_s((int)blockIdx.x));
             pg8::EpiRes E{X, rep == NREP(8) - 1 ? X : XDUM, D, ada_l + 5 * D, ADAW, nullptr, DN_ALPHA};
-            pg8::gemm_phase<pg8::EpiRes, pg8::StaticOrder, true, true>(F.lds + RING_OFF, g, S, E); }
+            pg8::gemm_phase<pg8::EpiRes, pg8::StaticOrder, true, true>(F.lds + RING_OFF, g, S, E);
+            if (ctx_split_ffn) {
+                pg8::Gemm gc{(const bf16*)(ws + WS_ACT), (const bf16*)(ws + WS_WOUT) + (size_t)l * D * DFF, MR, D, DFF / 4, DFF, DFF, 0, 0}; pg8::SplitOrder Sc; Sc.init(ML / 256, MC / 256, D / 256, 4, pg8::opaque_s(F.G), pg8::opaque_s((int)blockIdx.x));
+                pg8::EpiPart Ec{PARTC, D, ML / 256, (size_t)MC * D};
+                pg8::gemm_phase<pg8::EpiPart, pg8::SplitOrder, true, true>(F.lds + RING_OFF, gc, Sc, Ec); } }
             SEAM(pb + 5);
         }
         if (IN(pb + 6)) {
             const bool last = (l == DEPTH - 1);
             const int nrows = l < 2 ? MR : ML;
             for (int rep = 0; rep < NREP(6); ++rep) { const bool fin = rep == NREP(6) - 1;
-            p_layernorm(F, args, nrows, args.ln_ffn_g + (size_t)l * D, args.ln_ffn_b + (size_t)l * D, fin ? (last ? args.out : X) : XDUM, fin ? H : HDUM, last ? nullptr : ada_l + (size_t)NCOND * ADAW, 0, D); }
+            p_layernorm(F, args, nrows, args.ln_ffn_g + (size_t)l * D, args.ln_ffn_b + (size_t)l * D, fin ? (last ? args.out : X) : XDUM, fin ? H : HDUM, last ? nullptr : ada_l + (size_t)NCOND * ADAW, 0, D,
+                        ctx_split_ffn ? PARTC : nullptr, gate_ctx + 5 * D); }
             if (!last) SEAM(pb + 6);
         }
     }
```

After: 6.660 ms. Within noise of the previous version (-1.3%).
